# Optimization experiments

Hardware: AMD Instinct MI355X
Metric: run time of the kernel (lower is better)

Reference implementation:

```python
"""Hybrid diffusion / flow-matching backbone: one inference step for two request groups sharing the same weights.

Trunk of DEPTH post-norm (DeepNorm) layers. Layer i uses token mixer (i mod 2):
  0 -> bidirectional RWKV-7 time mixing (generalised delta rule, data-dependent decay, vector-valued
       in-context learning rate), one scan per direction with its own decay / iclr parameters, summed;
  1 -> bidirectional grouped-query attention, per-head RMS-normalised q/k, 2-D axial rotary positions on
       latent tokens (row = t // GRID_W, col = t % GRID_W), swept in 128-query blocks.
Every token mixer is followed by a PEER product-key expert-retrieval channel mixer.
Each sub-layer:  h = x * (1 + scale) + shift ;  x <- LayerNorm(ALPHA * x + gate * sublayer(h)),
(shift, scale, gate) = split(SiLU(cond) @ ada_w[i] + ada_b[i]); cond = c for latent tokens, c_ctx for context.
Context tokens read only context tokens; latent tokens read cached context tensors plus all latent tokens.

Inputs
  x_prompt   (BATCH, SEQ, D_MODEL)              context tokens of new requests (group i)
  x_sample   (DEC_BATCH, DEC_SEQ, D_MODEL)      noisy latent tokens of group ii (grid width GRID_W)
  c          (DEC_BATCH, D_MODEL)               conditioning vectors of group ii
  state_rwkv (DEC_BATCH, N_RWKV_LAYERS, 2, RWKV_HEADS, RWKV_HEAD, RWKV_HEAD)  final context scan states
             [forward, backward], state[i_value, j_key]
  cache_k    (DEC_BATCH, N_ATTN_LAYERS, PAST_LEN, KV_HEADS, HEAD_DIM)  context keys (RMS-normed, no rotary)
  cache_v    (DEC_BATCH, N_ATTN_LAYERS, PAST_LEN, KV_HEADS, HEAD_DIM)  context values
  c_ctx      (D_MODEL,)  learned constant conditioning vector of context tokens
  followed by the weights.
Output tuple
  (y_prompt       (BATCH, SEQ, D_MODEL),
   y_sample       (DEC_BATCH, DEC_SEQ, D_MODEL),
   new_state_rwkv (BATCH, N_RWKV_LAYERS, 2, RWKV_HEADS, RWKV_HEAD, RWKV_HEAD),
   new_cache_k    (BATCH, N_ATTN_LAYERS, SEQ, KV_HEADS, HEAD_DIM),
   new_cache_v    (BATCH, N_ATTN_LAYERS, SEQ, KV_HEADS, HEAD_DIM))
"""
import jax, jax.numpy as jnp
from jax import lax

D_MODEL = 1024
BATCH = 16
SEQ = 256
DEPTH = 4
DEC_BATCH = 8
DEC_SEQ = 1024
PAST_LEN = 512

GRID_W = 64
N_MIXERS = 2
N_RWKV_LAYERS = (DEPTH + 1) // 2
N_ATTN_LAYERS = DEPTH // 2
ALPHA = (2 * DEPTH) ** 0.25
BETA = (8 * DEPTH) ** -0.25
LN_EPS = 1e-5
RWKV_HEAD = 64
RWKV_HEADS = D_MODEL // RWKV_HEAD
DECAY_LORA = 64
ICLR_LORA = 64
GATE_LORA = 128
GN_EPS = RWKV_HEAD * 1e-5
HEAD_DIM = 64
N_HEADS = D_MODEL // HEAD_DIM
KV_HEADS = 4
GROUP = N_HEADS // KV_HEADS
Q_WIDTH = N_HEADS * HEAD_DIM
KV_WIDTH = KV_HEADS * HEAD_DIM
Q_BLOCK = 128
ROPE_THETA = 10000.0
ROPE_FREQS = HEAD_DIM // 4
ATTN_SCALE = HEAD_DIM ** -0.5
RMS_EPS = 1e-6
PEER_HEADS = 8
N_KEYS = 128
N_EXPERTS = N_KEYS * N_KEYS
PEER_QUERY = 256
PEER_HALF = PEER_QUERY // 2
PEER_TOPK = 16
PEER_BLOCK = 128


def residual_post_norm(x, branch, g, b):
    z = ALPHA * x.astype(jnp.float32) + branch.astype(jnp.float32)
    mu = jnp.mean(z, -1, keepdims=True)
    var = jnp.mean(jnp.square(z - mu), -1, keepdims=True)
    return ((z - mu) * lax.rsqrt(var + LN_EPS) * g + b).astype(x.dtype)


def rms_norm(x, g):
    xf = x.astype(jnp.float32)
    return (xf * lax.rsqrt(jnp.mean(xf * xf, -1, keepdims=True) + RMS_EPS) * g).astype(x.dtype)


def adaln_params(cond, w, b):
    return (jax.nn.silu(cond) @ w + b).reshape(cond.shape[0], 6, D_MODEL)


def modulate(x, shift, scale):
    return x * (1 + scale[:, None]) + shift[:, None]


def centred_shift(x):
    prev = jnp.pad(x[:, :-1], ((0, 0), (1, 0), (0, 0)))
    nxt = jnp.pad(x[:, 1:], ((0, 0), (0, 1), (0, 0)))
    return 0.5 * (prev + nxt)


def wkv_scan(r, w, k, v, kk, a, s0, reverse):
    def step(S, inp):
        r_t, w_t, k_t, v_t, kk_t, a_t = inp
        s_kk = jnp.einsum('bhij,bhj->bhi', S, kk_t)
        S = (S * w_t[:, :, None, :] - s_kk[..., None] * (kk_t * a_t)[:, :, None, :]
             + v_t[..., None] * k_t[:, :, None, :])
        return S, jnp.einsum('bhij,bhj->bhi', S, r_t)
    seq = tuple(jnp.swapaxes(t, 0, 1) for t in (r, w, k, v, kk, a))
    s_fin, y = lax.scan(step, s0, seq, reverse=reverse)
    return jnp.swapaxes(y, 0, 1), s_fin


def rwkv_time_mix(h, s0, mu, wrkv, wo, w0, w1, w2, a0, a1, a2, g1, g2, k_k, k_a, r_k, lnx_g, lnx_b):
    B, T, D = h.shape
    f32 = jnp.float32
    heads = lambda t: t.reshape(t.shape[:-1] + (RWKV_HEADS, RWKV_HEAD))
    xx = centred_shift(h) - h
    xr, xw, xk, xv, xa, xg = (h + xx * mu[m] for m in range(6))
    r = xr @ wrkv[0]
    k = xk @ wrkv[1]
    v = xv @ wrkv[2]
    wl = w0[:, None, None, :] + jnp.einsum('zbtl,zld->zbtd', jnp.tanh(jnp.einsum('btd,zdl->zbtl', xw, w1)), w2)
    decay = jnp.exp(-jnp.exp(-jax.nn.softplus(-wl.astype(f32)) - 0.5))
    a = jax.nn.sigmoid((a0[:, None, None, :] + jnp.einsum('zbtl,zld->zbtd', jnp.einsum('btd,zdl->zbtl', xa, a1), a2)).astype(f32))
    g = jax.nn.sigmoid(xg @ g1) @ g2
    kk = heads((k * k_k).astype(f32))
    kk = kk / jnp.maximum(jnp.sqrt(jnp.sum(kk * kk, -1, keepdims=True)), 1e-12)
    kd = k.astype(f32)[None] * (1 + (a - 1) * k_a.astype(f32))
    rf, vf = heads(r.astype(f32)), heads(v.astype(f32))
    s0 = s0.astype(f32)
    y_f, s_f = wkv_scan(rf, heads(decay[0]), heads(kd[0]), vf, kk, heads(a[0]), s0[:, 0], False)
    y_b, s_b = wkv_scan(rf, heads(decay[1]), heads(kd[1]), vf, kk, heads(a[1]), s0[:, 1], True)
    y = y_f + y_b
    ym = jnp.mean(y, -1, keepdims=True)
    yv = jnp.mean(jnp.square(y - ym), -1, keepdims=True)
    yn = ((y - ym) * lax.rsqrt(yv + GN_EPS)).reshape(B, T, D) * lnx_g + lnx_b
    bonus = jnp.sum(rf[None] * heads(kd) * r_k, axis=(0, -1))[..., None] * vf
    out = ((yn + bonus.reshape(B, T, D)).astype(h.dtype) * g) @ wo
    return out, jnp.stack([s_f, s_b], axis=1)


def axial_rope_angles(n):
    rows = n // GRID_W
    row = jnp.repeat(jnp.arange(rows), GRID_W).astype(jnp.float32)
    col = (jnp.arange(rows * GRID_W) % GRID_W).astype(jnp.float32)
    freqs = ROPE_THETA ** (-jnp.arange(ROPE_FREQS, dtype=jnp.float32) / ROPE_FREQS)
    ang = jnp.stack([row[:, None] * freqs, col[:, None] * freqs], axis=1)
    return jnp.cos(ang), jnp.sin(ang)


def apply_axial_rope(x, cos, sin):
    xs = x.astype(jnp.float32).reshape(x.shape[:-1] + (2, 2, ROPE_FREQS))
    bshape = (x.shape[1],) + (1,) * (x.ndim - 3) + (2, ROPE_FREQS)
    cos, sin = cos.reshape(bshape), sin.reshape(bshape)
    x1, x2 = xs[..., 0, :], xs[..., 1, :]
    out = jnp.stack([x1 * cos - x2 * sin, x2 * cos + x1 * sin], axis=-2)
    return out.reshape(x.shape).astype(x.dtype)


def attn_project(h, wqkv, qn, kn):
    B, n, _ = h.shape
    qkv = h @ wqkv
    q = rms_norm(qkv[..., :Q_WIDTH].reshape(B, n, KV_HEADS, GROUP, HEAD_DIM), qn)
    k = rms_norm(qkv[..., Q_WIDTH:Q_WIDTH + KV_WIDTH].reshape(B, n, KV_HEADS, HEAD_DIM), kn)
    v = qkv[..., Q_WIDTH + KV_WIDTH:].reshape(B, n, KV_HEADS, HEAD_DIM)
    return q, k, v


def block_attention(q, k, v):
    B, T = q.shape[:2]
    qb = jnp.moveaxis(q.reshape((B, T // Q_BLOCK, Q_BLOCK) + q.shape[2:]), 1, 0)
    def one_block(qi):
        s = jnp.einsum('bqkgd,bskd->bkgqs', qi, k).astype(jnp.float32) * ATTN_SCALE
        p = jax.nn.softmax(s, axis=-1).astype(v.dtype)
        return jnp.einsum('bkgqs,bskd->bqkgd', p, v)
    o = lax.map(one_block, qb)
    return jnp.moveaxis(o, 0, 1).reshape(q.shape)


def attention_context(h, wqkv, wo, qn, kn):
    q, k, v = attn_project(h, wqkv, qn, kn)
    o = block_attention(q, k, v)
    return o.reshape(h.shape[0], h.shape[1], Q_WIDTH) @ wo, k, v


def attention_latent(h, ctx_k, ctx_v, wqkv, wo, qn, kn):
    q, k, v = attn_project(h, wqkv, qn, kn)
    cos, sin = axial_rope_angles(h.shape[1])
    q = apply_axial_rope(q, cos, sin)
    k = apply_axial_rope(k, cos, sin)
    keys = jnp.concatenate([ctx_k.astype(k.dtype), k], axis=1)
    vals = jnp.concatenate([ctx_v.astype(v.dtype), v], axis=1)
    o = block_attention(q, keys, vals)
    return o.reshape(h.shape[0], h.shape[1], Q_WIDTH) @ wo


def peer_ffn(h, wq, sub_keys, u, v):
    B, n, D = h.shape
    x = h.reshape(B * n, D)
    q = (x @ wq).reshape(B * n, PEER_HEADS, 2, PEER_HALF)
    s = jnp.einsum('thzd,zkd->thzk', q, sub_keys).astype(jnp.float32)
    sv, si = lax.top_k(s, PEER_TOPK)
    cand = (sv[:, :, 0, :, None] + sv[:, :, 1, None, :]).reshape(B * n, PEER_HEADS, PEER_TOPK * PEER_TOPK)
    cv, ci = lax.top_k(cand, PEER_TOPK)
    i1 = jnp.take_along_axis(si[:, :, 0], ci // PEER_TOPK, axis=-1)
    i2 = jnp.take_along_axis(si[:, :, 1], ci % PEER_TOPK, axis=-1)
    idx = (i1 * N_KEYS + i2).reshape(-1, PEER_BLOCK, PEER_HEADS * PEER_TOPK)
    gate = jax.nn.softmax(cv, axis=-1).astype(x.dtype).reshape(-1, PEER_BLOCK, PEER_HEADS * PEER_TOPK)
    xb = x.reshape(-1, PEER_BLOCK, D)
    def experts(args):
        xt, it, gt = args
        act = jax.nn.gelu(jnp.einsum('tkd,td->tk', u[it], xt), approximate=False)
        return jnp.einsum('tk,tkd->td', gt * act, v[it])
    out = lax.map(experts, (xb, idx, gate))
    return out.reshape(B, n, D)


def setup_inputs(seed: int = 0) -> dict:
    key = jax.random.key(seed)
    ks = iter(jax.random.split(key, 40))
    nrm = lambda shape, scale: jax.random.normal(next(ks), shape, jnp.float32) * scale
    D = D_MODEL
    NR, NA = N_RWKV_LAYERS, N_ATTN_LAYERS
    return {
        'x_prompt': nrm((BATCH, SEQ, D), 1.0),
        'x_sample': nrm((DEC_BATCH, DEC_SEQ, D), 1.0),
        'c': nrm((DEC_BATCH, D), 1.0),
        'state_rwkv': nrm((DEC_BATCH, NR, 2, RWKV_HEADS, RWKV_HEAD, RWKV_HEAD), 1.0),
        'cache_k': nrm((DEC_BATCH, NA, PAST_LEN, KV_HEADS, HEAD_DIM), 1.0),
        'cache_v': nrm((DEC_BATCH, NA, PAST_LEN, KV_HEADS, HEAD_DIM), 1.0),
        'c_ctx': nrm((D,), 1.0),
        'ada_w': nrm((DEPTH, D, 6 * D), 0.5 * D ** -0.5),
        'ada_b': nrm((DEPTH, 6 * D), 0.02),
        'ln_g': 1.0 + nrm((DEPTH, 2, D), 0.02),
        'ln_b': nrm((DEPTH, 2, D), 0.02),
        'rwkv_mu': jax.random.uniform(next(ks), (NR, 6, D), jnp.float32),
        'rwkv_wrkv': nrm((NR, 3, D, D), D ** -0.5),
        'rwkv_wo': nrm((NR, D, D), BETA * D ** -0.5),
        'rwkv_w0': jax.random.uniform(next(ks), (NR, 2, D), jnp.float32, -6.0, -1.0),
        'rwkv_w1': nrm((NR, 2, D, DECAY_LORA), 0.1 * D ** -0.5),
        'rwkv_w2': nrm((NR, 2, DECAY_LORA, D), 0.1 * DECAY_LORA ** -0.5),
        'rwkv_a0': nrm((NR, 2, D), 0.1),
        'rwkv_a1': nrm((NR, 2, D, ICLR_LORA), 0.1 * D ** -0.5),
        'rwkv_a2': nrm((NR, 2, ICLR_LORA, D), 0.1 * ICLR_LORA ** -0.5),
        'rwkv_g1': nrm((NR, D, GATE_LORA), D ** -0.5),
        'rwkv_g2': nrm((NR, GATE_LORA, D), GATE_LORA ** -0.5),
        'rwkv_kk': 0.85 + nrm((NR, D), 0.05),
        'rwkv_ka': 1.0 + nrm((NR, D), 0.05),
        'rwkv_rk': nrm((NR, RWKV_HEADS, RWKV_HEAD), 0.1),
        'rwkv_lnx_g': 1.0 + nrm((NR, D), 0.02),
        'rwkv_lnx_b': nrm((NR, D), 0.02),
        'attn_wqkv': nrm((NA, D, Q_WIDTH + 2 * KV_WIDTH), D ** -0.5),
        'attn_wo': nrm((NA, Q_WIDTH, D), BETA * Q_WIDTH ** -0.5),
        'attn_qn': 1.0 + nrm((NA, HEAD_DIM), 0.02),
        'attn_kn': 1.0 + nrm((NA, HEAD_DIM), 0.02),
        'peer_wq': nrm((DEPTH, D, PEER_HEADS * PEER_QUERY), D ** -0.5),
        'peer_keys': nrm((DEPTH, 2, N_KEYS, PEER_HALF), PEER_HALF ** -0.5),
        'peer_u': nrm((DEPTH, N_EXPERTS, D), D ** -0.5),
        'peer_v': nrm((DEPTH, N_EXPERTS, D), BETA),
    }


def reference(x_prompt, x_sample, c, state_rwkv, cache_k, cache_v, c_ctx, ada_w, ada_b, ln_g, ln_b,
              rwkv_mu, rwkv_wrkv, rwkv_wo, rwkv_w0, rwkv_w1, rwkv_w2, rwkv_a0, rwkv_a1, rwkv_a2,
              rwkv_g1, rwkv_g2, rwkv_kk, rwkv_ka, rwkv_rk, rwkv_lnx_g, rwkv_lnx_b,
              attn_wqkv, attn_wo, attn_qn, attn_kn, peer_wq, peer_keys, peer_u, peer_v):
    xp, xs = x_prompt, x_sample
    states, keys_out, vals_out = [], [], []
    for i in range(DEPTH):
        j = i // N_MIXERS
        mod_p = adaln_params(c_ctx[None], ada_w[i], ada_b[i])
        mod_s = adaln_params(c, ada_w[i], ada_b[i])
        hp = modulate(xp, mod_p[:, 0], mod_p[:, 1])
        hs = modulate(xs, mod_s[:, 0], mod_s[:, 1])
        if i % N_MIXERS == 0:
            rw = (rwkv_mu[j], rwkv_wrkv[j], rwkv_wo[j], rwkv_w0[j], rwkv_w1[j], rwkv_w2[j],
                  rwkv_a0[j], rwkv_a1[j], rwkv_a2[j], rwkv_g1[j], rwkv_g2[j], rwkv_kk[j], rwkv_ka[j],
                  rwkv_rk[j], rwkv_lnx_g[j], rwkv_lnx_b[j])
            s_zero = jnp.zeros((xp.shape[0], 2, RWKV_HEADS, RWKV_HEAD, RWKV_HEAD), jnp.float32)
            op, s_ctx = rwkv_time_mix(hp, s_zero, *rw)
            os_, _ = rwkv_time_mix(hs, state_rwkv[:, j], *rw)
            states.append(s_ctx)
        else:
            op, kp, vp = attention_context(hp, attn_wqkv[j], attn_wo[j], attn_qn[j], attn_kn[j])
            os_ = attention_latent(hs, cache_k[:, j], cache_v[:, j], attn_wqkv[j], attn_wo[j], attn_qn[j], attn_kn[j])
            keys_out.append(kp)
            vals_out.append(vp)
        xp = residual_post_norm(xp, mod_p[:, 2][:, None] * op, ln_g[i, 0], ln_b[i, 0])
        xs = residual_post_norm(xs, mod_s[:, 2][:, None] * os_, ln_g[i, 0], ln_b[i, 0])
        hp = modulate(xp, mod_p[:, 3], mod_p[:, 4])
        hs = modulate(xs, mod_s[:, 3], mod_s[:, 4])
        fp = peer_ffn(hp, peer_wq[i], peer_keys[i], peer_u[i], peer_v[i])
        fs = peer_ffn(hs, peer_wq[i], peer_keys[i], peer_u[i], peer_v[i])
        xp = residual_post_norm(xp, mod_p[:, 5][:, None] * fp, ln_g[i, 1], ln_b[i, 1])
        xs = residual_post_norm(xs, mod_s[:, 5][:, None] * fs, ln_g[i, 1], ln_b[i, 1])
    new_state_rwkv = jnp.stack(states, axis=1)
    new_cache_k = jnp.stack(keys_out, axis=1)
    new_cache_v = jnp.stack(vals_out, axis=1)
    return (xp, xs, new_state_rwkv, new_cache_k, new_cache_v)
```

## Files before the change

kernel.hip:

```cpp
#include <hip/hip_runtime.h>
#include <hip/hip_cooperative_groups.h>
#include <stdint.h>
#include <string.h>
#include <math.h>
#include <stdio.h>

namespace cg = cooperative_groups;

typedef unsigned short bf16_t;
typedef __attribute__((ext_vector_type(8))) short bf16x8;
typedef __attribute__((ext_vector_type(4))) float f32x4;
typedef __attribute__((ext_vector_type(16))) float f32x16;

#define DEVINL __device__ __forceinline__
#define NTHREADS 512
#define NWAVES 8
#define GEMM_LDS 131072
#define SMEM_BYTES 163840
#define RW_N 3840

#define DM 1024
#define TCTX 4096
#define TLAT 8192
#define TT 12288
#define ALPHA_F 1.681792830507429f
#define LN_EPS_F 1e-5f
#define GN_EPS_F 6.4e-4f
#define RMS_EPS_F 1e-6f
#define QSCALE_F (0.125f * 1.4426950408889634f)

#define OUT_Y 0
#define OUT_STATE 12582912
#define OUT_CK 16777216
#define OUT_CV 18874368

struct Params {
  const float* in[35];
  float* out;
  float* mod;
  float* rope;
  bf16_t* rwkv_in_t;
  bf16_t* w2t;
  bf16_t* a2t;
  bf16_t* g2t;
  bf16_t* rwkv_wo_t;
  bf16_t* attn_wqkv_t;
  bf16_t* attn_wo_t;
  bf16_t* wq_t;
  bf16_t* keysb;
  bf16_t* ub;
  bf16_t* vb;
  float* uinv;
  float* vinv;
  bf16_t* Klat;
  bf16_t* VlatT;
  bf16_t* Kctx;
  bf16_t* VctxT;
  float* xbuf;
  float* zbuf;
  bf16_t* hbuf;
  bf16_t* abuf;
  char* U1;
  char* U2;
  char* U3;
  int* pidx;
  float* pgate;
  double freqs[16];
  unsigned* bar;
  int use_cg_sync;
  int pad0;
};

DEVINL int lane_id() { return (int)__builtin_amdgcn_mbcnt_hi(~0u, __builtin_amdgcn_mbcnt_lo(~0u, 0u)); }
DEVINL int tidx(int gwid) {
  int t = gwid * 64 + lane_id(); asm volatile("" : "+v"(t)); return t;
}
typedef __bf16 bf16v2_ __attribute__((ext_vector_type(2)));
typedef float f32v2_ __attribute__((ext_vector_type(2)));
DEVINL unsigned cvt_pk_bf16_(float lo, float hi) { f32v2_ v = {lo, hi}; bf16v2_ r = __builtin_convertvector(v, bf16v2_); return __builtin_bit_cast(unsigned, r); }
DEVINL bf16_t f2bf(float f) { return (bf16_t)(cvt_pk_bf16_(f, f) & 0xFFFFu); }
DEVINL float bf2f(bf16_t h) { return __uint_as_float(((unsigned)h) << 16); }
DEVINL unsigned pack2(float a, float b) { return cvt_pk_bf16_(a, b); }
DEVINL float bflo(unsigned u) { return __uint_as_float(u << 16); }
DEVINL float bfhi(unsigned u) { return __uint_as_float(u & 0xFFFF0000u); }

DEVINL unsigned umax_(unsigned a, unsigned b) { return a > b ? a : b; }
DEVINL unsigned umin_(unsigned a, unsigned b) { return a < b ? a : b; }
#define DPP_QP_1032 0xB1
#define DPP_QP_2301 0x4E
#define DPP_ROW_HALF_MIRROR 0x141
#define DPP_ROW_MIRROR 0x140
DEVINL unsigned row_max_u(unsigned v) {
  v = umax_(v, (unsigned)__builtin_amdgcn_update_dpp(0, (int)v, DPP_QP_1032, 0xf, 0xf, true));
  v = umax_(v, (unsigned)__builtin_amdgcn_update_dpp(0, (int)v, DPP_QP_2301, 0xf, 0xf, true));
  v = umax_(v, (unsigned)__builtin_amdgcn_update_dpp(0, (int)v, DPP_ROW_HALF_MIRROR, 0xf, 0xf, true));
  v = umax_(v, (unsigned)__builtin_amdgcn_update_dpp(0, (int)v, DPP_ROW_MIRROR, 0xf, 0xf, true));
  return v;
}
DEVINL float row_max_f(float v) {
  v = fmaxf(v, __int_as_float(__builtin_amdgcn_update_dpp(0, __float_as_int(v), DPP_QP_1032, 0xf, 0xf, true)));
  v = fmaxf(v, __int_as_float(__builtin_amdgcn_update_dpp(0, __float_as_int(v), DPP_QP_2301, 0xf, 0xf, true)));
  v = fmaxf(v, __int_as_float(__builtin_amdgcn_update_dpp(0, __float_as_int(v), DPP_ROW_HALF_MIRROR, 0xf, 0xf, true)));
  v = fmaxf(v, __int_as_float(__builtin_amdgcn_update_dpp(0, __float_as_int(v), DPP_ROW_MIRROR, 0xf, 0xf, true)));
  return v;
}
DEVINL float row_sum_f(float v) {
  v += __int_as_float(__builtin_amdgcn_update_dpp(0, __float_as_int(v), DPP_QP_1032, 0xf, 0xf, true));
  v += __int_as_float(__builtin_amdgcn_update_dpp(0, __float_as_int(v), DPP_QP_2301, 0xf, 0xf, true));
  v += __int_as_float(__builtin_amdgcn_update_dpp(0, __float_as_int(v), DPP_ROW_HALF_MIRROR, 0xf, 0xf, true));
  v += __int_as_float(__builtin_amdgcn_update_dpp(0, __float_as_int(v), DPP_ROW_MIRROR, 0xf, 0xf, true));
  return v;
}
DEVINL float rdl(float v, int l) { return __int_as_float(__builtin_amdgcn_readlane(__float_as_int(v), l)); }
DEVINL float wave_sum(float v) { const float r = row_sum_f(v); return (rdl(r, 0) + rdl(r, 16)) + (rdl(r, 32) + rdl(r, 48)); }
DEVINL float wave_max(float v) { const float r = row_max_f(v); return fmaxf(fmaxf(rdl(r, 0), rdl(r, 16)), fmaxf(rdl(r, 32), rdl(r, 48))); }
DEVINL float grp16_sum(float v) {
#pragma unroll
  for (int o = 8; o > 0; o >>= 1) v += __shfl_xor(v, o);
  return v;
}
DEVINL unsigned wave_max_u(unsigned v) {
#pragma unroll
  for (int o = 32; o > 0; o >>= 1) { unsigned t = (unsigned)__shfl_xor((int)v, o); v = v > t ? v : t; }
  return v;
}
DEVINL float sigmoidf_(float x) { return 1.0f / (1.0f + __expf(-x)); }
DEVINL float tanhf_(float x) { float e = __expf(-2.0f * fabsf(x)); float t = (1.0f - e) / (1.0f + e); return x < 0 ? -t : t; }
DEVINL unsigned ordf(float f) { unsigned u = __float_as_uint(f); return (u & 0x80000000u) ? ~u : (u | 0x80000000u); }

DEVINL int cond_of_row(int row) { return row < TCTX ? 8 : ((row - TCTX) >> 10); }


namespace pg8 {
#define PG8_LAS __attribute__((address_space(3)))
typedef unsigned u32x4 __attribute__((ext_vector_type(4)));
constexpr int BM = 256, BK = 64, HALF = 128, HTB = HALF * BK * 2, STAGE_BYTES = 8 * HTB, NXCD = 8, WGM = 8;
DEVINL int lds_byte(int r, int c) { const int st = (r >> 4) * 2 + (c >> 5), rr = r & 15, cc = c & 31, ob = rr * 64 + cc * 2; return st * 1024 + (ob ^ (((ob >> 9) & 1) << 5)); }
DEVINL void stage_rc(int b, int& R, int& C) { const int st = b / 1024, sb = b % 1024, swz = sb ^ (((sb >> 9) & 1) << 5); R = (st >> 1) * 16 + swz / 64; C = (st & 1) * 32 + (swz % 64) / 2; }
DEVINL int perm32(int rho) { const int n = rho >> 4, i = rho & 15; return 8 * (i >> 2) + 4 * n + (i & 3); }
struct Unit { int pm, pn; };
struct StaticOrder {
  int nM, nN, nwg, G, c;
  DEVINL void init(int M, int N, int G_, int c_) { nM = M / BM; nN = N / BM; nwg = nM * nN; G = G_; c = c_; }
  DEVINL bool next(int i, Unit& u) const {
    const long L = (long)i * G + c; if (L >= nwg) return false;
    int wgid = (int)L; { const int q = nwg / NXCD, r = nwg % NXCD, xcd = wgid % NXCD, off = wgid / NXCD; wgid = (xcd < r ? xcd * (q + 1) : r * (q + 1) + (xcd - r) * q) + off; }
    const int nig = WGM * nN, gid = wgid / nig, fm = gid * WGM, gsz = (nM - fm) < WGM ? (nM - fm) : WGM;
    u.pm = fm + ((wgid % nig) % gsz); u.pn = (wgid % nig) / gsz; return true;
  }
};
DEVINL unsigned cvt_pk_bf16(float lo, float hi) { return cvt_pk_bf16_(lo, hi); }

template <class Epi, class ASel>
DEVINL void gemm_phase(PG8_LAS unsigned char* lds, const ASel& asel, const bf16_t* Bt, const int K, const StaticOrder& S, const Epi& E, int gwid) {
  const int tid = tidx(gwid), wid = __builtin_amdgcn_readfirstlane(tid >> 6), lane = tid & 63, wr = wid >> 2, wc = wid & 3, fr = lane & 15, fq = lane >> 4;
  const int nt = K / BK;
  unsigned voffA[2], voffB[2];
#pragma unroll
  for (int i = 0; i < 2; ++i) { int R, C; stage_rc(tid * 16 + i * 8192, R, C); const int Rb = Epi::PERM ? ((R & ~31) + perm32(R & 31)) : R;
    voffA[i] = (unsigned)(R * K + C) * 2u; voffB[i] = (unsigned)(Rb * K + C) * 2u; }
  const size_t kstep = (size_t)(BK * 2);
  const size_t hstep = (size_t)HALF * K * 2;
  const size_t tstep = 2 * hstep;
  const unsigned ldsw = (unsigned)wid * 1024u;
  const int aoff = lds_byte(wr * 64 + fr, fq * 8), boff = lds_byte(wc * 32 + fr, fq * 8);
#define PG8_SA(b, h) (((b) * 2 + (h)) * HTB)
#define PG8_SB(b, h) ((4 + (b) * 2 + (h)) * HTB)
#define PG8_STAGE(bufoff, gbase, voff) do { _Pragma("unroll") for (int _i = 0; _i < 2; ++_i) \
    __builtin_amdgcn_global_load_lds((const unsigned*)((const char*)(gbase) + (voff)[_i]), (PG8_LAS unsigned*)(lds + (bufoff) + ldsw + _i * 8192), 16, 0, 0); } while (0)
#define PG8_LDA(dst, b, h) do { _Pragma("unroll") for (int m = 0; m < 4; ++m) _Pragma("unroll") for (int k = 0; k < 2; ++k) dst[m][k] = *(const PG8_LAS bf16x8*)(lds + PG8_SA(b, h) + aoff + m * 2048 + k * 1024); } while (0)
#define PG8_LDB(dst, b, h) do { _Pragma("unroll") for (int n = 0; n < 2; ++n) _Pragma("unroll") for (int k = 0; k < 2; ++k) dst[n][k] = *(const PG8_LAS bf16x8*)(lds + PG8_SB(b, h) + boff + n * 2048 + k * 1024); } while (0)
#define PG8_MMA(ai, bj, At, Bt_) do { __builtin_amdgcn_s_setprio(1); _Pragma("unroll") for (int m = 0; m < 4; ++m) _Pragma("unroll") for (int n = 0; n < 2; ++n) _Pragma("unroll") for (int k = 0; k < 2; ++k) \
    acc[ai][bj][m][n] = __builtin_amdgcn_mfma_f32_16x16x32_bf16(Bt_[n][k], At[m][k], acc[ai][bj][m][n], 0, 0, 0); __builtin_amdgcn_s_setprio(0); } while (0)
#define PG8_WAIT_V(n) asm volatile("s_waitcnt vmcnt(" #n ")" ::: "memory")
#define PG8_WAIT_L(n) asm volatile("s_waitcnt lgkmcnt(" #n ")" ::: "memory")
#define PG8_BAR __builtin_amdgcn_s_barrier()
#define PG8_SCHED __builtin_amdgcn_sched_barrier(0)
  Unit cur, nxt; int ui = 0;
  if (!S.next(0, cur)) return;
  f32x4 acc[2][2][4][2];
#pragma unroll
  for (int a = 0; a < 2; ++a)
#pragma unroll
    for (int b = 0; b < 2; ++b)
#pragma unroll
      for (int m = 0; m < 4; ++m)
#pragma unroll
        for (int n = 0; n < 2; ++n) acc[a][b][m][n] = (f32x4){0.f, 0.f, 0.f, 0.f};
  bf16x8 At[4][2], B0[2][2], B1[2][2];
  const char* cA = asel(cur.pn) + (size_t)cur.pm * tstep; const char* cB = (const char*)Bt + (size_t)cur.pn * tstep;
  PG8_STAGE(PG8_SB(0, 0), cB, voffB); PG8_STAGE(PG8_SA(0, 0), cA, voffA); PG8_STAGE(PG8_SB(0, 1), cB + hstep, voffB); PG8_STAGE(PG8_SA(0, 1), cA + hstep, voffA);
  if (wr == 1) PG8_BAR;
  PG8_WAIT_V(4); PG8_BAR;
  PG8_STAGE(PG8_SB(1, 0), cB + kstep, voffB); PG8_STAGE(PG8_SA(1, 0), cA + kstep, voffA); PG8_STAGE(PG8_SB(1, 1), cB + hstep + kstep, voffB);
  PG8_WAIT_V(6); PG8_BAR;
  for (;;) {
    const bool has_next = S.next(ui + 1, nxt);
    const char* nA = has_next ? asel(nxt.pn) + (size_t)nxt.pm * tstep : cA; const char* nB = has_next ? (const char*)Bt + (size_t)nxt.pn * tstep : cB;
    for (int t = 0; t < nt; t += 2) {
      const bool last = (t == nt - 2);
      const char* a1 = cA + (size_t)(t + 1) * kstep;
      const char* a2 = last ? nA : cA + (size_t)(t + 2) * kstep; const char* b2 = last ? nB : cB + (size_t)(t + 2) * kstep;
      const char* a3 = a2 + kstep; const char* b3 = b2 + kstep;
      PG8_LDB(B0, 0, 0); PG8_SCHED; PG8_LDA(At, 0, 0); PG8_STAGE(PG8_SA(1, 1), a1 + hstep, voffA);
      PG8_WAIT_L(8); PG8_BAR; PG8_WAIT_L(0); PG8_MMA(0, 0, At, B0); PG8_BAR; PG8_SCHED;
      PG8_LDB(B1, 0, 1); PG8_STAGE(PG8_SB(0, 0), b2, voffB);
      PG8_BAR; PG8_WAIT_L(0); PG8_MMA(0, 1, At, B1); PG8_BAR;
      PG8_LDA(At, 0, 1); PG8_STAGE(PG8_SA(0, 0), a2, voffA);
      PG8_BAR; PG8_WAIT_L(0); PG8_MMA(1, 0, At, B0); PG8_BAR; PG8_SCHED;
      PG8_STAGE(PG8_SB(0, 1), b2 + hstep, voffB);
      PG8_WAIT_V(6); PG8_BAR; PG8_MMA(1, 1, At, B1); PG8_BAR;
      PG8_LDB(B0, 1, 0); PG8_SCHED; PG8_LDA(At, 1, 0); PG8_STAGE(PG8_SA(0, 1), a2 + hstep, voffA);
      PG8_WAIT_L(8); PG8_BAR; PG8_WAIT_L(0); PG8_MMA(0, 0, At, B0); PG8_BAR; PG8_SCHED;
      PG8_LDB(B1, 1, 1); PG8_STAGE(PG8_SB(1, 0), b3, voffB);
      PG8_BAR; PG8_WAIT_L(0); PG8_MMA(0, 1, At, B1); PG8_BAR;
      PG8_LDA(At, 1, 1); PG8_STAGE(PG8_SA(1, 0), a3, voffA);
      PG8_BAR; PG8_WAIT_L(0); PG8_MMA(1, 0, At, B0); PG8_BAR; PG8_SCHED;
      PG8_STAGE(PG8_SB(1, 1), b3 + hstep, voffB);
      PG8_WAIT_V(6); PG8_BAR; PG8_MMA(1, 1, At, B1); PG8_BAR;
    }
    E(acc, cur, wr, wc, fr, fq);
    if (!has_next) break;
#pragma unroll
    for (int a = 0; a < 2; ++a)
#pragma unroll
      for (int b = 0; b < 2; ++b)
#pragma unroll
        for (int m = 0; m < 4; ++m)
#pragma unroll
          for (int n = 0; n < 2; ++n) acc[a][b][m][n] = (f32x4){0.f, 0.f, 0.f, 0.f};
    cur = nxt; cA = nA; cB = nB; ++ui;
  }
  PG8_WAIT_V(0);
  if (wr == 0) PG8_BAR;
  PG8_BAR;
#undef PG8_SA
#undef PG8_SB
#undef PG8_STAGE
#undef PG8_LDA
#undef PG8_LDB
#undef PG8_MMA
#undef PG8_WAIT_V
#undef PG8_WAIT_L
#undef PG8_BAR
#undef PG8_SCHED
}
struct ASelOne { const char* A; DEVINL const char* operator()(int) const { return A; } };
}

DEVINL void gemm_tile_128(const bf16_t* __restrict__ A, int lda, const bf16_t* __restrict__ Bt, int ldb, int K,
                          char* smem_half, f32x4 (&acc)[4][4], int gwid) {
  const int tid = tidx(gwid) & 255, wid = tid >> 6, lane = tid & 63;
  const int wr = wid >> 1, wc = wid & 1, fr = lane & 15, fq = lane >> 4;
  char* SA = smem_half;
  char* SB = smem_half + 8192;
#pragma unroll
  for (int m = 0; m < 4; ++m)
#pragma unroll
    for (int n = 0; n < 4; ++n) acc[m][n] = (f32x4){0.f, 0.f, 0.f, 0.f};
  for (int k0 = 0; k0 < K; k0 += 32) {
#pragma unroll
    for (int i = 0; i < 2; ++i) {
      int b = tid * 16 + i * 4096;
      int r = b >> 6, c = (b & 63) >> 1;
      __builtin_amdgcn_global_load_lds((const unsigned*)(A + (size_t)r * lda + k0 + c), (unsigned*)(SA + b), 16, 0, 0);
      __builtin_amdgcn_global_load_lds((const unsigned*)(Bt + (size_t)r * ldb + k0 + c), (unsigned*)(SB + b), 16, 0, 0);
    }
    asm volatile("s_waitcnt vmcnt(0)" ::: "memory");
    __syncthreads();
    bf16x8 a[4], b[4];
#pragma unroll
    for (int m = 0; m < 4; ++m) a[m] = *reinterpret_cast<const bf16x8*>(SA + (wr * 64 + m * 16 + fr) * 64 + fq * 16);
#pragma unroll
    for (int n = 0; n < 4; ++n) b[n] = *reinterpret_cast<const bf16x8*>(SB + (wc * 64 + n * 16 + fr) * 64 + fq * 16);
#pragma unroll
    for (int m = 0; m < 4; ++m)
#pragma unroll
      for (int n = 0; n < 4; ++n) acc[m][n] = __builtin_amdgcn_mfma_f32_16x16x32_bf16(a[m], b[n], acc[m][n], 0, 0, 0);
    __syncthreads();
  }
}

#define GEMM_LANE_VARS \
  const int tid = tidx(gwid) & 255, wid = tid >> 6, lane = tid & 63; \
  const int wr = wid >> 1, wc = wid & 1, fr = lane & 15, fq = lane >> 4; \
  (void)tid; (void)wid; (void)lane; (void)wr; (void)wc; (void)fr; (void)fq;

DEVINL void get_tjob(const Params& p, int ji, const float*& src, bf16_t*& dst, int& K, int& N) {
  if (ji < 28) {
    int j = ji / 14, s = ji % 14;
    bf16_t* rw = p.rwkv_in_t + (size_t)j * RW_N * 1024;
    if (s < 3) { src = p.in[12] + ((size_t)(j * 3 + s) << 20); dst = rw + ((size_t)s << 20); K = 1024; N = 1024; }
    else if (s < 5) { int z = s - 3; src = p.in[15] + (size_t)(j * 2 + z) * 65536; dst = rw + (size_t)(3072 + z * 64) * 1024; K = 1024; N = 64; }
    else if (s < 7) { int z = s - 5; src = p.in[18] + (size_t)(j * 2 + z) * 65536; dst = rw + (size_t)(3328 + z * 64) * 1024; K = 1024; N = 64; }
    else if (s == 7) { src = p.in[20] + (size_t)j * 131072; dst = rw + (size_t)3584 * 1024; K = 1024; N = 128; }
    else if (s < 10) { int z = s - 8; src = p.in[16] + (size_t)(j * 2 + z) * 65536; dst = p.w2t + (size_t)(j * 2 + z) * 65536; K = 64; N = 1024; }
    else if (s < 12) { int z = s - 10; src = p.in[19] + (size_t)(j * 2 + z) * 65536; dst = p.a2t + (size_t)(j * 2 + z) * 65536; K = 64; N = 1024; }
    else if (s == 12) { src = p.in[21] + (size_t)j * 131072; dst = p.g2t + (size_t)j * 131072; K = 128; N = 1024; }
    else { src = p.in[13] + ((size_t)j << 20); dst = p.rwkv_wo_t + ((size_t)j << 20); K = 1024; N = 1024; }
  } else if (ji < 32) {
    int j = (ji - 28) >> 1, s = (ji - 28) & 1;
    if (s == 0) { src = p.in[27] + (size_t)j * 1024 * 1536; dst = p.attn_wqkv_t + (size_t)j * 1536 * 1024; K = 1024; N = 1536; }
    else { src = p.in[28] + ((size_t)j << 20); dst = p.attn_wo_t + ((size_t)j << 20); K = 1024; N = 1024; }
  } else {
    int i = ji - 32;
    src = p.in[31] + (size_t)i * 1024 * 2048; dst = p.wq_t + (size_t)i * 2048 * 1024; K = 1024; N = 2048;
  }
}

DEVINL void sincos_d(double x, float& c, float& s) {
  const double TWO_PI = 6.283185307179586476925;
  double r = x - TWO_PI * rint(x / TWO_PI);
  double r2 = r * r;
  double ts = r, tc = 1.0, ss = r, cs = 1.0;
#pragma unroll 1
  for (int n = 1; n <= 14; ++n) {
    tc = -tc * r2 / (double)((2 * n - 1) * (2 * n));
    ts = -ts * r2 / (double)((2 * n) * (2 * n + 1));
    cs += tc; ss += ts;
  }
  c = (float)cs; s = (float)ss;
}

DEVINL void phase_prep(const Params& p, int w, int nw, char* smem, int gwid) {
  const int tid = tidx(gwid);
  {
    float (*tile)[65] = reinterpret_cast<float (*)[65]>(smem);
    int toff = 0;
    for (int ji = 0; ji < 36; ++ji) {
      const float* src; bf16_t* dst; int K, N;
      get_tjob(p, ji, src, dst, K, N);
      const int tn = N >> 6, nt = (K >> 6) * tn;
      int t0 = (w - (toff % nw) + nw) % nw;
      for (int t = t0; t < nt; t += nw) {
        const int k0 = (t / tn) << 6, n0 = (t % tn) << 6;
#pragma unroll
        for (int i = 0; i < 2; ++i) {
          int r = (tid >> 4) + 32 * i, c = (tid & 15) * 4;
          float4 v = *reinterpret_cast<const float4*>(src + (size_t)(k0 + r) * N + n0 + c);
          tile[r][c] = v.x; tile[r][c + 1] = v.y; tile[r][c + 2] = v.z; tile[r][c + 3] = v.w;
        }
        __syncthreads();
        {
          int q = tid;
          int n = q >> 3, kc = (q & 7) * 8;
          uint4 o;
          o.x = pack2(tile[kc + 0][n], tile[kc + 1][n]);
          o.y = pack2(tile[kc + 2][n], tile[kc + 3][n]);
          o.z = pack2(tile[kc + 4][n], tile[kc + 5][n]);
          o.w = pack2(tile[kc + 6][n], tile[kc + 7][n]);
          *reinterpret_cast<uint4*>(dst + (size_t)(n0 + n) * K + k0 + kc) = o;
        }
        __syncthreads();
      }
      toff += nt;
    }
  }
  const size_t gtid = (size_t)w * NTHREADS + tid, gn = (size_t)nw * NTHREADS;
  {
    const int lane = tid & 63;
    const int gw2 = w * NWAVES + (tid >> 6), ngw2 = nw * NWAVES;
    unsigned char* u4 = reinterpret_cast<unsigned char*>(p.ub);
    unsigned char* v4 = reinterpret_cast<unsigned char*>(p.vb);
    unsigned char* usc = u4 + (size_t)65536 * 512;
    unsigned char* vsc = v4 + (size_t)65536 * 512;
    for (int r = gw2; r < 2 * 65536; r += ngw2) {
      const bool isv = r >= 65536;
      const int row = isv ? r - 65536 : r;
      const float* srow = (isv ? p.in[34] : p.in[33]) + (size_t)row * 1024 + lane * 16;
      float x[16];
#pragma unroll
      for (int q = 0; q < 4; ++q) { const float4 v = reinterpret_cast<const float4*>(srow)[q]; x[q * 4] = v.x; x[q * 4 + 1] = v.y; x[q * 4 + 2] = v.z; x[q * 4 + 3] = v.w; }
      float mx = 0.f;
#pragma unroll
      for (int q = 0; q < 16; ++q) mx = fmaxf(mx, fabsf(x[q]));
      mx = fmaxf(mx, __shfl_xor(mx, 1));
      const unsigned yb = __float_as_uint(mx * (1.0f / 6.0f));
      unsigned eb = ((yb >> 23) & 0xFFu) + ((yb & 0x7FFFFFu) ? 1u : 0u);
      eb = eb < 1u ? 1u : (eb > 254u ? 254u : eb);
      if (mx == 0.f) eb = 127u;
      const float inv = __uint_as_float((254u - eb) << 23);
      unsigned w0 = 0, w1 = 0;
#define Q4(q) w0 = __builtin_amdgcn_cvt_scalef32_pk_fp4_f32(w0, x[2 * q] * inv, x[2 * q + 1] * inv, 1.0f, q); \
               w1 = __builtin_amdgcn_cvt_scalef32_pk_fp4_f32(w1, x[8 + 2 * q] * inv, x[8 + 2 * q + 1] * inv, 1.0f, q);
      Q4(0) Q4(1) Q4(2) Q4(3)
#undef Q4
      uint2 o2; o2.x = w0; o2.y = w1;
      *reinterpret_cast<uint2*>((isv ? v4 : u4) + (size_t)row * 512 + lane * 8) = o2;
      if ((lane & 1) == 0) {
        const int b = lane >> 1;
        if (isv) vsc[(size_t)row * 32 + b] = (unsigned char)eb;
        else usc[(size_t)row * 32 + (b & 3) * 8 + (b >> 2)] = (unsigned char)eb;
      }
    }
    const size_t gtid0 = (size_t)w * NTHREADS + tid, gn0 = (size_t)nw * NTHREADS;
    const size_t nk8 = (size_t)4 * 2 * 128 * 128 / 8;
    for (size_t i = gtid0; i < nk8; i += gn0) {
      const float4* su = reinterpret_cast<const float4*>(p.in[32]) + i * 2;
      float4 a = su[0], b = su[1];
      uint4 o; o.x = pack2(a.x, a.y); o.y = pack2(a.z, a.w); o.z = pack2(b.x, b.y); o.w = pack2(b.z, b.w);
      reinterpret_cast<uint4*>(p.keysb)[i] = o;
    }
  }
  {
    const size_t nk = (size_t)8 * 2 * 512 * 4 * 64;
    for (size_t i = gtid; i < nk; i += gn) {
      int d = i & 63, kvh = (i >> 6) & 3, s = (i >> 8) & 511, j = (i >> 17) & 1, b = (int)(i >> 18);
      p.Klat[((size_t)((j * 8 + b) * 4 + kvh) * 1536 + s) * 64 + d] = f2bf(p.in[4][i]);
      p.VlatT[((size_t)((j * 8 + b) * 4 + kvh) * 64 + d) * 1536 + s] = f2bf(p.in[5][i]);
    }
  }
  for (size_t i = gtid; i < 1024; i += gn) {
    int pos = (int)(i >> 4), f = (int)(i & 15);
    float c, s; sincos_d((double)pos * p.freqs[f], c, s);
    p.rope[i * 2] = c; p.rope[i * 2 + 1] = s;
  }
  {
    const size_t n4 = (size_t)TT * DM / 4, nc4 = (size_t)TCTX * DM / 4;
    for (size_t i = gtid; i < n4; i += gn) {
      float4 v = (i < nc4) ? reinterpret_cast<const float4*>(p.in[0])[i] : reinterpret_cast<const float4*>(p.in[1])[i - nc4];
      reinterpret_cast<float4*>(p.xbuf)[i] = v;
    }
  }
  {
    float* sc = reinterpret_cast<float*>(smem);
    float* red = sc + 9 * 1024;
    bool loaded = false;
    for (int item = w; item < 384; item += nw) {
      if (!loaded) {
        __syncthreads();
        for (int e = tid; e < 9 * 1024; e += NTHREADS) {
          int c = e >> 10, d = e & 1023;
          float v = (c < 8) ? p.in[2][c * 1024 + d] : p.in[6][d];
          sc[e] = v / (1.0f + __expf(-v));
        }
        __syncthreads();
        loaded = true;
      }
      const int i = item / 96, cc = item % 96;
      const int col = cc * 64 + (tid & 63), ks = tid >> 6;
      float acc[9];
#pragma unroll
      for (int c = 0; c < 9; ++c) acc[c] = 0.f;
      const float* wp = p.in[7] + (size_t)i * 1024 * 6144 + col;
      for (int d0 = ks * 128; d0 < ks * 128 + 128; d0 += 16) {
        float wv[16];
#pragma unroll
        for (int u = 0; u < 16; ++u) wv[u] = wp[(size_t)(d0 + u) * 6144];
#pragma unroll
        for (int u = 0; u < 16; ++u)
#pragma unroll
          for (int c = 0; c < 9; ++c) acc[c] += sc[c * 1024 + d0 + u] * wv[u];
      }
#pragma unroll
      for (int c = 0; c < 9; ++c) red[(ks * 9 + c) * 64 + (tid & 63)] = acc[c];
      __syncthreads();
      for (int o = tid; o < 576; o += NTHREADS) {
        int c = o >> 6, cl = o & 63;
        float s = 0.f;
#pragma unroll
        for (int k2 = 0; k2 < 8; ++k2) s += red[(k2 * 9 + c) * 64 + cl];
        int n = cc * 64 + cl;
        p.mod[((size_t)i * 9 + c) * 6144 + n] = s + p.in[8][i * 6144 + n];
      }
      __syncthreads();
    }
  }
}

DEVINL void phase_r1(const Params& p, int layer, int w, int nw, int gwid) {
  const int j = layer >> 1;
  const int lane = tidx(gwid) & 63;
  const int gw = w * NWAVES + (tidx(gwid) >> 6), ngw = nw * NWAVES;
  bf16_t* A6 = reinterpret_cast<bf16_t*>(p.U1);
  const float* mu = p.in[11] + (size_t)j * 6 * 1024;
  for (int row = gw; row < TT; row += ngw) {
    int t, Tlen;
    if (row < TCTX) { t = row & 255; Tlen = 256; } else { t = (row - TCTX) & 1023; Tlen = 1024; }
    const int cond = cond_of_row(row);
    const float* sh = p.mod + ((size_t)layer * 9 + cond) * 6144;
    const float* sc = sh + 1024;
    const bool hasp = t > 0, hasn = t < Tlen - 1;
#pragma unroll
    for (int k = 0; k < 4; ++k) {
      const int col = k * 256 + lane * 4;
      const float4 xc = *reinterpret_cast<const float4*>(p.xbuf + (size_t)row * DM + col);
      float4 xp = make_float4(0, 0, 0, 0), xn = make_float4(0, 0, 0, 0);
      if (hasp) xp = *reinterpret_cast<const float4*>(p.xbuf + (size_t)(row - 1) * DM + col);
      if (hasn) xn = *reinterpret_cast<const float4*>(p.xbuf + (size_t)(row + 1) * DM + col);
      const float4 s4 = *reinterpret_cast<const float4*>(sh + col);
      const float4 c4 = *reinterpret_cast<const float4*>(sc + col);
      float h[4], xx[4];
      const float xcv[4] = {xc.x, xc.y, xc.z, xc.w}, xpv[4] = {xp.x, xp.y, xp.z, xp.w}, xnv[4] = {xn.x, xn.y, xn.z, xn.w};
      const float shv[4] = {s4.x, s4.y, s4.z, s4.w}, scv[4] = {c4.x, c4.y, c4.z, c4.w};
#pragma unroll
      for (int e = 0; e < 4; ++e) {
        float g = 1.0f + scv[e];
        h[e] = xcv[e] * g + shv[e];
        float hp = hasp ? (xpv[e] * g + shv[e]) : 0.f;
        float hn = hasn ? (xnv[e] * g + shv[e]) : 0.f;
        xx[e] = 0.5f * (hp + hn) - h[e];
      }
#pragma unroll
      for (int m = 0; m < 6; ++m) {
        const float4 m4 = *reinterpret_cast<const float4*>(mu + m * 1024 + col);
        uint2 o;
        o.x = pack2(h[0] + xx[0] * m4.x, h[1] + xx[1] * m4.y);
        o.y = pack2(h[2] + xx[2] * m4.z, h[3] + xx[3] * m4.w);
        *reinterpret_cast<uint2*>(A6 + ((size_t)m * TT + row) * DM + col) = o;
      }
    }
  }
}

#define U1_AA_OFF ((size_t)2 * TT * DM * 4)
#define U1_GG_OFF (U1_AA_OFF + (size_t)2 * TT * DM * 2)

struct ASelR2 {
  const char* A6;
  DEVINL const char* operator()(int pn) const {
    const int idx = pn < 12 ? (pn >> 2) : (pn - 9);
    const int m = (0x541320 >> (4 * idx)) & 7;
    return A6 + (size_t)m * TT * DM * 2;
  }
};
struct EpiR2 {
  static constexpr bool PERM = true;
  bf16_t *rb, *lw;
  DEVINL void operator()(const f32x4 (&acc)[2][2][4][2], const pg8::Unit& u, int wr, int wc, int fr, int fq) const {
    const int row0 = u.pm * 256 + wr * 64 + fr;
    const int pn = u.pn;
    if (pn < 12) {
      bf16_t* dst = rb + (size_t)(pn >> 2) * TT * DM;
      const int col0 = (pn & 3) * 256 + wc * 32 + 8 * fq;
#pragma unroll
      for (int ai = 0; ai < 2; ++ai)
#pragma unroll
        for (int m = 0; m < 4; ++m) {
          bf16_t* rowp = dst + (size_t)(row0 + ai * 128 + m * 16) * DM + col0;
#pragma unroll
          for (int bj = 0; bj < 2; ++bj) {
            const f32x4 v0 = acc[ai][bj][m][0], v1 = acc[ai][bj][m][1];
            pg8::u32x4 o; o.x = pg8::cvt_pk_bf16(v0[0], v0[1]); o.y = pg8::cvt_pk_bf16(v0[2], v0[3]); o.z = pg8::cvt_pk_bf16(v1[0], v1[1]); o.w = pg8::cvt_pk_bf16(v1[2], v1[3]);
            *reinterpret_cast<pg8::u32x4*>(rowp + bj * 128) = o;
          }
        }
    } else {
      bf16_t* dst = lw + (size_t)(pn - 12) * TT * 128;
      const int col0 = wc * 32 + 8 * fq;
      const float kx = (pn == 12 ? 2.0f : 1.0f) * 1.4426950408889634f, ka = pn == 12 ? 2.0f : 1.0f, kb = pn == 12 ? -1.0f : 0.0f;
#pragma unroll
      for (int ai = 0; ai < 2; ++ai)
#pragma unroll
        for (int m = 0; m < 4; ++m) {
          f32x4 v0 = acc[ai][0][m][0], v1 = acc[ai][0][m][1];
          if (pn != 13) {
#pragma unroll
            for (int e = 0; e < 4; ++e) {
              const float s0 = __builtin_amdgcn_rcpf(1.0f + __builtin_amdgcn_exp2f(-kx * v0[e]));
              const float s1 = __builtin_amdgcn_rcpf(1.0f + __builtin_amdgcn_exp2f(-kx * v1[e]));
              v0[e] = ka * s0 + kb; v1[e] = ka * s1 + kb;
            }
          }
          asm volatile("" ::: "memory");
          pg8::u32x4 o; o.x = pg8::cvt_pk_bf16(v0[0], v0[1]); o.y = pg8::cvt_pk_bf16(v0[2], v0[3]); o.z = pg8::cvt_pk_bf16(v1[0], v1[1]); o.w = pg8::cvt_pk_bf16(v1[2], v1[3]);
          *reinterpret_cast<pg8::u32x4*>(dst + (size_t)(row0 + ai * 128 + m * 16) * 128 + col0) = o;
        }
    }
  }
};
DEVINL void phase_r2(const Params& p, int layer, int w, int nw, char* smem, int gwid) {
  const int j = layer >> 1;
  bf16_t* rb = reinterpret_cast<bf16_t*>(p.U2);
  EpiR2 E;
  E.rb = rb; E.lw = p.abuf;
  ASelR2 as; as.A6 = p.U1;
  pg8::StaticOrder S; S.init(TT, RW_N, nw, w);
  pg8::gemm_phase<EpiR2, ASelR2>((PG8_LAS unsigned char*)smem, as, p.rwkv_in_t + (size_t)j * RW_N * 1024, 1024, S, E, gwid);
}

DEVINL void phase_r3(const Params& p, int layer, int w, int nw, char* smem, int gwid) {
  const int j = layer >> 1;
  GEMM_LANE_VARS
  const int half = tidx(gwid) >> 8;
  char* sh = smem + half * 16384;
  const bf16_t* lw = p.abuf;
  const bf16_t* la = lw + (size_t)TT * 128;
  const bf16_t* lg = la + (size_t)TT * 128;
  float* wdec = reinterpret_cast<float*>(p.U1);
  bf16_t* aa = reinterpret_cast<bf16_t*>(p.U1 + U1_AA_OFF);
  bf16_t* gg = reinterpret_cast<bf16_t*>(p.U1 + U1_GG_OFF);
  const int NTILES = 96 * 40;
  for (int it = 0; it * nw * 2 < NTILES; ++it) {
    int tile = (it * nw + w) * 2 + half;
    const bool valid = tile < NTILES;
    if (!valid) tile = 0;
    const int ct = tile / 96, rt = tile % 96;
    const int job = ct >> 3, nt = ct & 7;
    const int row0 = rt * 128, col0 = nt * 128;
    f32x4 acc[4][4];
    if (job < 2) {
      const int z = job;
      gemm_tile_128(lw + (size_t)row0 * 128 + z * 64, 128, p.w2t + (size_t)(j * 2 + z) * 65536 + (size_t)col0 * 64, 64, 64, sh, acc, gwid);
      if (valid) {
        const float* w0 = p.in[14] + (size_t)(j * 2 + z) * 1024;
#pragma unroll
        for (int m = 0; m < 4; ++m)
#pragma unroll
          for (int n = 0; n < 4; ++n)
#pragma unroll
            for (int jj = 0; jj < 4; ++jj) {
              int row = row0 + wr * 64 + m * 16 + fq * 4 + jj, col = col0 + wc * 64 + n * 16 + fr;
              float wl = acc[m][n][jj] + w0[col];
              wdec[((size_t)z * TT + row) * DM + col] = __expf(-0.6065306597126334f * sigmoidf_(wl));
            }
      }
    } else if (job < 4) {
      const int z = job - 2;
      gemm_tile_128(la + (size_t)row0 * 128 + z * 64, 128, p.a2t + (size_t)(j * 2 + z) * 65536 + (size_t)col0 * 64, 64, 64, sh, acc, gwid);
      if (valid) {
        const float* a0 = p.in[17] + (size_t)(j * 2 + z) * 1024;
#pragma unroll
        for (int m = 0; m < 4; ++m)
#pragma unroll
          for (int n = 0; n < 4; ++n)
#pragma unroll
            for (int jj = 0; jj < 4; ++jj) {
              int row = row0 + wr * 64 + m * 16 + fq * 4 + jj, col = col0 + wc * 64 + n * 16 + fr;
              aa[((size_t)z * TT + row) * DM + col] = f2bf(sigmoidf_(acc[m][n][jj] + a0[col]));
            }
      }
    } else {
      gemm_tile_128(lg + (size_t)row0 * 128, 128, p.g2t + (size_t)j * 131072 + (size_t)col0 * 128, 128, 128, sh, acc, gwid);
      if (valid) {
#pragma unroll
        for (int m = 0; m < 4; ++m)
#pragma unroll
          for (int n = 0; n < 4; ++n)
#pragma unroll
            for (int jj = 0; jj < 4; ++jj) {
              int row = row0 + wr * 64 + m * 16 + fq * 4 + jj, col = col0 + wc * 64 + n * 16 + fr;
              gg[(size_t)row * DM + col] = f2bf(acc[m][n][jj]);
            }
      }
    }
  }
  {
    const int l64 = tidx(gwid) & 63;
    const int gw = w * NWAVES + (tidx(gwid) >> 6), ngw = nw * NWAVES;
    const bf16_t* kb = reinterpret_cast<const bf16_t*>(p.U2) + (size_t)TT * DM;
    bf16_t* kkb = reinterpret_cast<bf16_t*>(p.U2) + (size_t)3 * TT * DM;
    const float* k_k = p.in[22] + j * 1024;
    for (int row = gw; row < TT; row += ngw) {
#pragma unroll
      for (int k = 0; k < 4; ++k) {
        const int col = k * 256 + l64 * 4;
        const uint2 k2 = *reinterpret_cast<const uint2*>(kb + (size_t)row * DM + col);
        const float4 kk4 = *reinterpret_cast<const float4*>(k_k + col);
        float v0 = bflo(k2.x) * kk4.x, v1 = bfhi(k2.x) * kk4.y, v2 = bflo(k2.y) * kk4.z, v3 = bfhi(k2.y) * kk4.w;
        float ss = grp16_sum(v0 * v0 + v1 * v1 + v2 * v2 + v3 * v3);
        float inv = 1.0f / fmaxf(sqrtf(ss), 1e-12f);
        uint2 o; o.x = pack2(v0 * inv, v1 * inv); o.y = pack2(v2 * inv, v3 * inv);
        *reinterpret_cast<uint2*>(kkb + (size_t)row * DM + col) = o;
      }
    }
  }
}

typedef __attribute__((ext_vector_type(4))) short bf16x4;
#define R4_WAVE_LDS 36864
DEVINL unsigned short bfbits(float f) { return f2bf(f); }
DEVINL bf16x4 pack4(float a, float b, float c, float d) {
  union { bf16x4 v; unsigned u[2]; } r; r.u[0] = pack2(a, b); r.u[1] = pack2(c, d); return r.v;
}
DEVINL void phase_r4(const Params& p, int layer, int w, int nw, char* smem, int gwid) {
  const int j = layer >> 1;
  const int lane = tidx(gwid) & 63, wid = __builtin_amdgcn_readfirstlane(tidx(gwid) >> 6);
  const int fr = lane & 15, fq = lane >> 4;
  if (wid >= 3) return;
  const bf16_t* rb = reinterpret_cast<const bf16_t*>(p.U2);
  const bf16_t* kb = rb + (size_t)TT * DM;
  const bf16_t* vb = kb + (size_t)TT * DM;
  const bf16_t* kkb = vb + (size_t)TT * DM;
  const float* wdec = reinterpret_cast<const float*>(p.U1);
  const bf16_t* aa = reinterpret_cast<const bf16_t*>(p.U1 + U1_AA_OFF);
  float* yout = reinterpret_cast<float*>(p.U3);
  char* wl = smem + wid * R4_WAVE_LDS;
  bf16_t* khR = reinterpret_cast<bf16_t*>(wl);
  bf16_t* ahR = khR + 1024;
  bf16_t* qhR = ahR + 1024;
  bf16_t* rhR = qhR + 1024;
  bf16_t* qhT = rhR + 1024;
  bf16_t* AtT = qhT + 1024;
  bf16_t* KtT = AtT + 1024;
  bf16_t* vT = KtT + 1024;
  float* NfT = reinterpret_cast<float*>(vT + 1024);
  float* WCf = NfT + 256;
  bf16_t* TTl = reinterpret_cast<bf16_t*>(WCf + 64);
  bf16_t* AkqR = TTl + 256;
  bf16_t* GR = AkqR + 256;
  bf16_t* QpR = khR;
  char* rawb = wl + 20480;
  const bf16_t* rawR = reinterpret_cast<const bf16_t*>(rawb);
  const bf16_t* rawK = rawR + 1024;
  const bf16_t* rawKK = rawK + 1024;
  const bf16_t* rawA = rawKK + 1024;
  const bf16_t* rawV = rawA + 1024;
  const float* rawW = reinterpret_cast<const float*>(rawb + 10240);
  {
    const int c = w + nw * wid;
    if (c >= 768) return;
    int seq, h, z;
    if (c < 256) { seq = 16 + (c >> 5); h = (c >> 1) & 15; z = c & 1; }
    else { int cc = c - 256; seq = cc >> 5; h = (cc >> 1) & 15; z = cc & 1; }
    const int Tlen = seq < 16 ? 256 : 1024;
    const int base = seq < 16 ? seq * 256 : TCTX + (seq - 16) * 1024;
    const int colb = h * 64;
    const float kal = p.in[23][j * 1024 + colb + lane];
    f32x4 ST[4][4];
    if (seq >= 16) {
      const float* s0 = p.in[3] + ((((size_t)(seq - 16) * 2 + j) * 2 + z) * 16 + h) * 4096;
#pragma unroll
      for (int b = 0; b < 4; ++b)
#pragma unroll
        for (int nb = 0; nb < 4; ++nb) ST[b][nb] = *reinterpret_cast<const f32x4*>(s0 + (size_t)(16 * nb + fr) * 64 + 16 * b + 4 * fq);
    } else {
#pragma unroll
      for (int b = 0; b < 4; ++b)
#pragma unroll
        for (int nb = 0; nb < 4; ++nb) ST[b][nb] = (f32x4){0.f, 0.f, 0.f, 0.f};
    }
#define R4_DMA(t0_) do { \
      _Pragma("unroll") for (int i_ = 0; i_ < 2; ++i_) { \
        const int t_ = (t0_) + 8 * i_ + (lane >> 3); \
        const int row_ = base + (z == 0 ? t_ : (Tlen - 1 - t_)); \
        const size_t o_ = (size_t)row_ * DM + colb + (lane & 7) * 8; \
        __builtin_amdgcn_global_load_lds((const unsigned*)(rb + o_), (unsigned*)(rawb + i_ * 1024 + lane * 16), 16, 0, 0); \
        __builtin_amdgcn_global_load_lds((const unsigned*)(kb + o_), (unsigned*)(rawb + 2048 + i_ * 1024 + lane * 16), 16, 0, 0); \
        __builtin_amdgcn_global_load_lds((const unsigned*)(kkb + o_), (unsigned*)(rawb + 4096 + i_ * 1024 + lane * 16), 16, 0, 0); \
        __builtin_amdgcn_global_load_lds((const unsigned*)(aa + (size_t)z * TT * DM + o_), (unsigned*)(rawb + 6144 + i_ * 1024 + lane * 16), 16, 0, 0); \
        __builtin_amdgcn_global_load_lds((const unsigned*)(vb + o_), (unsigned*)(rawb + 8192 + i_ * 1024 + lane * 16), 16, 0, 0); \
      } \
      _Pragma("unroll") for (int i_ = 0; i_ < 4; ++i_) { \
        const int t_ = (t0_) + 4 * i_ + (lane >> 4); \
        const int row_ = base + (z == 0 ? t_ : (Tlen - 1 - t_)); \
        __builtin_amdgcn_global_load_lds((const unsigned*)(wdec + ((size_t)z * TT + row_) * DM + colb + (lane & 15) * 4), (unsigned*)(rawb + 10240 + i_ * 1024 + lane * 16), 16, 0, 0); \
      } } while (0)
    R4_DMA(0);
#pragma unroll 1
    for (int t0 = 0; t0 < Tlen; t0 += 16) {
      asm volatile("s_waitcnt vmcnt(0)" ::: "memory");
      __builtin_amdgcn_wave_barrier();
      {
        float wx[16];
#pragma unroll
        for (int t = 0; t < 16; ++t) wx[t] = rawW[t * 64 + lane];
        float WCl = 1.0f;
#pragma unroll
        for (int t = 0; t < 16; ++t) WCl *= wx[t];
        WCf[lane] = WCl;
        float Wc = 1.0f;
#pragma unroll
        for (int tp = 0; tp < 8; ++tp) {
          float at2[2], kt2[2], qh2[2];
          unsigned vb2[2];
#pragma unroll
          for (int u = 0; u < 2; ++u) {
            const int t = tp * 2 + u;
            const float rr = bf2f(rawR[t * 64 + lane]), kx = bf2f(rawK[t * 64 + lane]), kkx = bf2f(rawKK[t * 64 + lane]);
            const float ax = bf2f(rawA[t * 64 + lane]);
            vb2[u] = rawV[t * 64 + lane];
            const float kd = kx * (1.0f + (ax - 1.0f) * kal);
            const float kka = kkx * ax;
            const float qh = Wc * kkx;
            Wc *= wx[t];
            const float rh = Wc * rr;
            const float iw = __builtin_amdgcn_rcpf(Wc);
            const float kh = kd * iw, ah = kka * iw;
            khR[t * 64 + lane] = f2bf(kh); ahR[t * 64 + lane] = f2bf(ah);
            qhR[t * 64 + lane] = f2bf(qh); rhR[t * 64 + lane] = f2bf(rh);
            at2[u] = ah * WCl; kt2[u] = kh * WCl; qh2[u] = qh;
          }
          *reinterpret_cast<unsigned*>(AtT + lane * 16 + tp * 2) = pack2(at2[0], at2[1]);
          *reinterpret_cast<unsigned*>(KtT + lane * 16 + tp * 2) = pack2(kt2[0], kt2[1]);
          *reinterpret_cast<unsigned*>(qhT + lane * 16 + tp * 2) = pack2(qh2[0], qh2[1]);
          *reinterpret_cast<unsigned*>(vT + lane * 16 + tp * 2) = vb2[0] | (vb2[1] << 16);
        }
      }
      asm volatile("s_waitcnt lgkmcnt(0)" ::: "memory");
      if (t0 + 16 < Tlen) R4_DMA(t0 + 16);
      __builtin_amdgcn_wave_barrier();
      f32x4 Akq = {0.f, 0.f, 0.f, 0.f}, Aaq = Akq, Akr = Akq, Aar = Akq;
      {
#pragma unroll
        for (int ks = 0; ks < 2; ++ks) {
          const bf16x8 khA = *reinterpret_cast<const bf16x8*>(khR + fr * 64 + ks * 32 + fq * 8);
          const bf16x8 ahA = *reinterpret_cast<const bf16x8*>(ahR + fr * 64 + ks * 32 + fq * 8);
          const bf16x8 qhB = *reinterpret_cast<const bf16x8*>(qhR + fr * 64 + ks * 32 + fq * 8);
          const bf16x8 rhB = *reinterpret_cast<const bf16x8*>(rhR + fr * 64 + ks * 32 + fq * 8);
          Akq = __builtin_amdgcn_mfma_f32_16x16x32_bf16(khA, qhB, Akq, 0, 0, 0);
          Aaq = __builtin_amdgcn_mfma_f32_16x16x32_bf16(ahA, qhB, Aaq, 0, 0, 0);
          Akr = __builtin_amdgcn_mfma_f32_16x16x32_bf16(khA, rhB, Akr, 0, 0, 0);
          Aar = __builtin_amdgcn_mfma_f32_16x16x32_bf16(ahA, rhB, Aar, 0, 0, 0);
        }
#pragma unroll
        for (int e = 0; e < 4; ++e) {
          const int s = 4 * fq + e;
          if (!(s < fr)) { Akq[e] = 0.f; Aaq[e] = 0.f; }
          if (!(s <= fr)) { Akr[e] = 0.f; Aar[e] = 0.f; }
        }
      }
      __builtin_amdgcn_wave_barrier();
      *reinterpret_cast<f32x4*>(NfT + fr * 16 + 4 * fq) = Aaq;
#pragma unroll
      for (int e = 0; e < 4; ++e) AkqR[(4 * fq + e) * 16 + fr] = f2bf(Akq[e]);
      __builtin_amdgcn_wave_barrier();
      {
        float Tr[16];
#pragma unroll
        for (int t = 0; t < 16; ++t) {
          float acc = (fr == t) ? 1.0f : 0.0f;
#pragma unroll
          for (int x = 0; x < t; ++x) acc -= Tr[x] * NfT[t * 16 + x];
          Tr[t] = acc;
        }
        if (fq == 0) {
#pragma unroll
          for (int t = 0; t < 16; ++t) TTl[t * 16 + fr] = f2bf(Tr[t]);
        }
      }
      __builtin_amdgcn_wave_barrier();
      const bf16x4 Tb = *reinterpret_cast<const bf16x4*>(TTl + fr * 16 + fq * 4);
      f32x4 G;
      {
        const bf16x4 AkqA = *reinterpret_cast<const bf16x4*>(AkqR + fr * 16 + fq * 4);
        G = __builtin_amdgcn_mfma_f32_16x16x16bf16_1k(AkqA, Tb, (f32x4){0.f, 0.f, 0.f, 0.f}, 0, 0, 0);
#pragma unroll
        for (int b = 0; b < 4; ++b) {
          const bf16x4 qa = *reinterpret_cast<const bf16x4*>(qhT + (16 * b + fr) * 16 + fq * 4);
          const f32x4 qp = __builtin_amdgcn_mfma_f32_16x16x16bf16_1k(qa, Tb, (f32x4){0.f, 0.f, 0.f, 0.f}, 0, 0, 0);
          *reinterpret_cast<bf16x4*>(QpR + fr * 64 + 16 * b + 4 * fq) = pack4(qp[0], qp[1], qp[2], qp[3]);
        }
#pragma unroll
        for (int e = 0; e < 4; ++e) GR[(4 * fq + e) * 16 + fr] = f2bf(G[e]);
      }
      __builtin_amdgcn_wave_barrier();
      f32x4 H, Zb[4];
      {
        const bf16x4 GA = *reinterpret_cast<const bf16x4*>(GR + fr * 16 + fq * 4);
        const bf16x4 AarB = pack4(Aar[0], Aar[1], Aar[2], Aar[3]);
        const f32x4 hm = __builtin_amdgcn_mfma_f32_16x16x16bf16_1k(GA, AarB, (f32x4){0.f, 0.f, 0.f, 0.f}, 0, 0, 0);
        H = Akr - hm;
#pragma unroll
        for (int b = 0; b < 4; ++b) {
          const bf16x4 AtB = *reinterpret_cast<const bf16x4*>(AtT + (16 * b + fr) * 16 + fq * 4);
          const f32x4 zm = __builtin_amdgcn_mfma_f32_16x16x16bf16_1k(GA, AtB, (f32x4){0.f, 0.f, 0.f, 0.f}, 0, 0, 0);
          const bf16x4 ktv = *reinterpret_cast<const bf16x4*>(KtT + (16 * b + fr) * 16 + fq * 4);
          union { bf16x4 v; unsigned short s[4]; } ku; ku.v = ktv;
          Zb[b][0] = bf2f(ku.s[0]) - zm[0]; Zb[b][1] = bf2f(ku.s[1]) - zm[1]; Zb[b][2] = bf2f(ku.s[2]) - zm[2]; Zb[b][3] = bf2f(ku.s[3]) - zm[3];
        }
      }
      bf16x8 QpA[2], rhA[2], AY, AS[4];
      {
#pragma unroll
        for (int ks = 0; ks < 2; ++ks) {
          union { bf16x8 v; bf16x4 h[2]; } u1, u2;
          u1.h[0] = *reinterpret_cast<const bf16x4*>(QpR + fr * 64 + 32 * ks + 4 * fq);
          u1.h[1] = *reinterpret_cast<const bf16x4*>(QpR + fr * 64 + 32 * ks + 16 + 4 * fq);
          u2.h[0] = *reinterpret_cast<const bf16x4*>(rhR + fr * 64 + 32 * ks + 4 * fq);
          u2.h[1] = *reinterpret_cast<const bf16x4*>(rhR + fr * 64 + 32 * ks + 16 + 4 * fq);
          QpA[ks] = u1.v; rhA[ks] = u2.v;
        }
        {
          union { bf16x8 v; bf16x4 h[2]; } u;
          u.h[0] = pack4(Aar[0], Aar[1], Aar[2], Aar[3]); u.h[1] = pack4(H[0], H[1], H[2], H[3]);
          AY = u.v;
        }
#pragma unroll
        for (int b = 0; b < 4; ++b) {
          union { bf16x8 v; bf16x4 h[2]; } u;
          u.h[0] = *reinterpret_cast<const bf16x4*>(AtT + (16 * b + fr) * 16 + fq * 4);
          u.h[1] = pack4(Zb[b][0], Zb[b][1], Zb[b][2], Zb[b][3]);
          AS[b] = u.v;
        }
      }
#pragma unroll
      for (int nb = 0; nb < 4; ++nb) {
        bf16x8 Bhi[2];
#pragma unroll
        for (int ks = 0; ks < 2; ++ks) {
          union { bf16x8 v; unsigned u[4]; } hi;
          hi.u[0] = pack2(ST[2 * ks][nb][0], ST[2 * ks][nb][1]); hi.u[1] = pack2(ST[2 * ks][nb][2], ST[2 * ks][nb][3]);
          hi.u[2] = pack2(ST[2 * ks + 1][nb][0], ST[2 * ks + 1][nb][1]); hi.u[3] = pack2(ST[2 * ks + 1][nb][2], ST[2 * ks + 1][nb][3]);
          Bhi[ks] = hi.v;
        }
        f32x4 P = {0.f, 0.f, 0.f, 0.f}, R = {0.f, 0.f, 0.f, 0.f};
        P = __builtin_amdgcn_mfma_f32_16x16x32_bf16(QpA[0], Bhi[0], P, 0, 0, 0);
        P = __builtin_amdgcn_mfma_f32_16x16x32_bf16(QpA[1], Bhi[1], P, 0, 0, 0);
        R = __builtin_amdgcn_mfma_f32_16x16x32_bf16(rhA[0], Bhi[0], R, 0, 0, 0);
        R = __builtin_amdgcn_mfma_f32_16x16x32_bf16(rhA[1], Bhi[1], R, 0, 0, 0);
        bf16x8 X;
        {
          union { bf16x8 v; bf16x4 h[2]; } u;
          u.h[0] = pack4(-P[0], -P[1], -P[2], -P[3]);
          u.h[1] = *reinterpret_cast<const bf16x4*>(vT + (16 * nb + fr) * 16 + fq * 4);
          X = u.v;
        }
        const f32x4 Y = __builtin_amdgcn_mfma_f32_16x16x32_bf16(AY, X, R, 0, 0, 0);
#pragma unroll
        for (int e = 0; e < 4; ++e) {
          const int t = t0 + 4 * fq + e;
          const int row = base + (z == 0 ? t : (Tlen - 1 - t));
          yout[((size_t)z * TT + row) * DM + colb + 16 * nb + fr] = Y[e];
        }
#pragma unroll
        for (int b = 0; b < 4; ++b) {
          const f32x4 wcv = *reinterpret_cast<const f32x4*>(WCf + 16 * b + 4 * fq);
          ST[b][nb] = __builtin_amdgcn_mfma_f32_16x16x32_bf16(AS[b], X, ST[b][nb] * wcv, 0, 0, 0);
        }
        __builtin_amdgcn_sched_barrier(0);
      }
    }
    if (seq < 16) {
      const int l2 = tidx(gwid) & 63, fr2 = l2 & 15, fq2 = l2 >> 4;
      float* so = p.out + OUT_STATE + ((((size_t)seq * 2 + j) * 2 + z) * 16 + h) * 4096;
#pragma unroll
      for (int b = 0; b < 4; ++b)
#pragma unroll
        for (int nb = 0; nb < 4; ++nb) *reinterpret_cast<f32x4*>(so + (size_t)(16 * nb + fr2) * 64 + 16 * b + 4 * fq2) = ST[b][nb];
    }
  }
}

DEVINL void phase_r5(const Params& p, int layer, int w, int nw, int gwid) {
  const int j = layer >> 1;
  const int lane = tidx(gwid) & 63;
  const int gw = w * NWAVES + (tidx(gwid) >> 6), ngw = nw * NWAVES;
  const bf16_t* rb = reinterpret_cast<const bf16_t*>(p.U2);
  const bf16_t* kb = rb + (size_t)TT * DM;
  const bf16_t* vb = kb + (size_t)TT * DM;
  const bf16_t* aa = reinterpret_cast<const bf16_t*>(p.U1 + U1_AA_OFF);
  const bf16_t* gg = reinterpret_cast<const bf16_t*>(p.U1 + U1_GG_OFF);
  const float* yin = reinterpret_cast<const float*>(p.U3);
  const float* ka = p.in[23] + j * 1024;
  const float* rk = p.in[24] + j * 1024;
  const float* lg = p.in[25] + j * 1024;
  const float* lb = p.in[26] + j * 1024;
  for (int row = gw; row < TT; row += ngw) {
#pragma unroll
    for (int k = 0; k < 4; ++k) {
      const int col = k * 256 + lane * 4;
      const size_t o = (size_t)row * DM + col;
      const float4 yf = *reinterpret_cast<const float4*>(yin + o);
      const float4 yb = *reinterpret_cast<const float4*>(yin + (size_t)TT * DM + o);
      const uint2 r2 = *reinterpret_cast<const uint2*>(rb + o);
      const uint2 k2 = *reinterpret_cast<const uint2*>(kb + o);
      const uint2 v2 = *reinterpret_cast<const uint2*>(vb + o);
      const uint2 a02 = *reinterpret_cast<const uint2*>(aa + o);
      const uint2 a12 = *reinterpret_cast<const uint2*>(aa + (size_t)TT * DM + o);
      const uint2 g2 = *reinterpret_cast<const uint2*>(gg + o);
      const float4 ka4 = *reinterpret_cast<const float4*>(ka + col);
      const float4 rk4 = *reinterpret_cast<const float4*>(rk + col);
      const float4 lg4 = *reinterpret_cast<const float4*>(lg + col);
      const float4 lb4 = *reinterpret_cast<const float4*>(lb + col);
      float y[4] = {yf.x + yb.x, yf.y + yb.y, yf.z + yb.z, yf.w + yb.w};
      float r[4] = {bflo(r2.x), bfhi(r2.x), bflo(r2.y), bfhi(r2.y)};
      float kx[4] = {bflo(k2.x), bfhi(k2.x), bflo(k2.y), bfhi(k2.y)};
      float v[4] = {bflo(v2.x), bfhi(v2.x), bflo(v2.y), bfhi(v2.y)};
      float a0[4] = {bflo(a02.x), bfhi(a02.x), bflo(a02.y), bfhi(a02.y)};
      float a1[4] = {bflo(a12.x), bfhi(a12.x), bflo(a12.y), bfhi(a12.y)};
      float g[4] = {bflo(g2.x), bfhi(g2.x), bflo(g2.y), bfhi(g2.y)};
      float kav[4] = {ka4.x, ka4.y, ka4.z, ka4.w}, rkv[4] = {rk4.x, rk4.y, rk4.z, rk4.w};
      float lgv[4] = {lg4.x, lg4.y, lg4.z, lg4.w}, lbv[4] = {lb4.x, lb4.y, lb4.z, lb4.w};
      float sm = y[0] + y[1] + y[2] + y[3];
      sm = grp16_sum(sm);
      const float mean = sm * (1.0f / 64.0f);
      float sv = 0.f, sb = 0.f;
#pragma unroll
      for (int e = 0; e < 4; ++e) {
        float d = y[e] - mean; sv += d * d;
        float kd0 = kx[e] * (1.0f + (a0[e] - 1.0f) * kav[e]);
        float kd1 = kx[e] * (1.0f + (a1[e] - 1.0f) * kav[e]);
        sb += r[e] * (kd0 + kd1) * rkv[e];
      }
      sv = grp16_sum(sv); sb = grp16_sum(sb);
      const float rstd = rsqrtf(sv * (1.0f / 64.0f) + GN_EPS_F);
      float o4[4];
#pragma unroll
      for (int e = 0; e < 4; ++e) {
        float yn = (y[e] - mean) * rstd * lgv[e] + lbv[e];
        o4[e] = (yn + sb * v[e]) * g[e];
      }
      uint2 oo; oo.x = pack2(o4[0], o4[1]); oo.y = pack2(o4[2], o4[3]);
      *reinterpret_cast<uint2*>(p.abuf + o) = oo;
    }
  }
}

struct EpiWO {
  static constexpr bool PERM = false;
  const float* x; const float* mod; float* z; int layer;
  DEVINL void operator()(const f32x4 (&acc)[2][2][4][2], const pg8::Unit& u, int wr, int wc, int fr, int fq) const {
    const int row0 = u.pm * 256 + wr * 64 + fr, col0 = u.pn * 256 + wc * 32 + 4 * fq;
    const float* gate = mod + ((size_t)layer * 9 + cond_of_row(u.pm * 256)) * 6144 + 2 * 1024;
    f32x4 gv[2][2];
#pragma unroll
    for (int bj = 0; bj < 2; ++bj)
#pragma unroll
      for (int n = 0; n < 2; ++n) gv[bj][n] = *reinterpret_cast<const f32x4*>(gate + col0 + bj * 128 + n * 16);
#pragma unroll
    for (int ai = 0; ai < 2; ++ai)
#pragma unroll
      for (int m = 0; m < 4; ++m) {
        const size_t off = (size_t)(row0 + ai * 128 + m * 16) * DM + col0;
#pragma unroll
        for (int bj = 0; bj < 2; ++bj)
#pragma unroll
          for (int n = 0; n < 2; ++n) {
            const f32x4 xv = *reinterpret_cast<const f32x4*>(x + off + bj * 128 + n * 16);
            *reinterpret_cast<f32x4*>(z + off + bj * 128 + n * 16) = ALPHA_F * xv + gv[bj][n] * acc[ai][bj][m][n];
          }
        asm volatile("" ::: "memory");
      }
  }
};
DEVINL void phase_wo(const Params& p, int layer, int w, int nw, char* smem, int gwid) {
  const int j = layer >> 1;
  const bf16_t* Wt = ((layer & 1) ? p.attn_wo_t : p.rwkv_wo_t) + ((size_t)j << 20);
  EpiWO E; E.x = p.xbuf; E.mod = p.mod; E.z = p.zbuf; E.layer = layer;
  pg8::ASelOne as; as.A = (const char*)p.abuf;
  pg8::StaticOrder S; S.init(TT, 1024, nw, w);
  pg8::gemm_phase<EpiWO, pg8::ASelOne>((PG8_LAS unsigned char*)smem, as, Wt, 1024, S, E, gwid);
}

DEVINL void phase_ln1(const Params& p, int layer, int w, int nw, int gwid) {
  const int lane = tidx(gwid) & 63;
  const int gw = w * NWAVES + (tidx(gwid) >> 6), ngw = nw * NWAVES;
  const float* lng = p.in[9] + (size_t)(layer * 2 + 0) * 1024;
  const float* lnb = p.in[10] + (size_t)(layer * 2 + 0) * 1024;
  for (int row = gw; row < TT; row += ngw) {
    const float* md = p.mod + ((size_t)layer * 9 + cond_of_row(row)) * 6144;
    float4 z[4];
    float s = 0.f;
#pragma unroll
    for (int k = 0; k < 4; ++k) {
      z[k] = *reinterpret_cast<const float4*>(p.zbuf + (size_t)row * DM + k * 256 + lane * 4);
      s += z[k].x + z[k].y + z[k].z + z[k].w;
    }
    const float mean = wave_sum(s) * (1.0f / 1024.0f);
    float sv = 0.f;
#pragma unroll
    for (int k = 0; k < 4; ++k) {
      float a = z[k].x - mean, b = z[k].y - mean, c = z[k].z - mean, d = z[k].w - mean;
      sv += a * a + b * b + c * c + d * d;
    }
    const float rstd = rsqrtf(wave_sum(sv) * (1.0f / 1024.0f) + LN_EPS_F);
#pragma unroll
    for (int k = 0; k < 4; ++k) {
      const int col = k * 256 + lane * 4;
      const float4 g4 = *reinterpret_cast<const float4*>(lng + col);
      const float4 b4 = *reinterpret_cast<const float4*>(lnb + col);
      const float4 sh = *reinterpret_cast<const float4*>(md + 3 * 1024 + col);
      const float4 sc = *reinterpret_cast<const float4*>(md + 4 * 1024 + col);
      float4 x1;
      x1.x = (z[k].x - mean) * rstd * g4.x + b4.x;
      x1.y = (z[k].y - mean) * rstd * g4.y + b4.y;
      x1.z = (z[k].z - mean) * rstd * g4.z + b4.z;
      x1.w = (z[k].w - mean) * rstd * g4.w + b4.w;
      *reinterpret_cast<float4*>(p.xbuf + (size_t)row * DM + col) = x1;
      uint2 o;
      o.x = pack2(x1.x * (1.0f + sc.x) + sh.x, x1.y * (1.0f + sc.y) + sh.y);
      o.y = pack2(x1.z * (1.0f + sc.z) + sh.z, x1.w * (1.0f + sc.w) + sh.w);
      *reinterpret_cast<uint2*>(p.hbuf + (size_t)row * DM + col) = o;
    }
  }
}

struct EpiBf16 {
  static constexpr bool PERM = true;
  bf16_t* O; int ldc;
  DEVINL void operator()(const f32x4 (&acc)[2][2][4][2], const pg8::Unit& u, int wr, int wc, int fr, int fq) const {
    const int row0 = u.pm * 256 + wr * 64 + fr, col0 = u.pn * 256 + wc * 32 + 8 * fq;
#pragma unroll
    for (int ai = 0; ai < 2; ++ai)
#pragma unroll
      for (int m = 0; m < 4; ++m) {
        bf16_t* rowp = O + (size_t)(row0 + ai * 128 + m * 16) * ldc + col0;
#pragma unroll
        for (int bj = 0; bj < 2; ++bj) {
          const f32x4 v0 = acc[ai][bj][m][0], v1 = acc[ai][bj][m][1];
          pg8::u32x4 o; o.x = pg8::cvt_pk_bf16(v0[0], v0[1]); o.y = pg8::cvt_pk_bf16(v0[2], v0[3]); o.z = pg8::cvt_pk_bf16(v1[0], v1[1]); o.w = pg8::cvt_pk_bf16(v1[2], v1[3]);
          *reinterpret_cast<pg8::u32x4*>(rowp + bj * 128) = o;
        }
      }
  }
};

DEVINL void phase_p1(const Params& p, int layer, int w, int nw, char* smem, int gwid) {
  EpiBf16 E; E.O = reinterpret_cast<bf16_t*>(p.U1); E.ldc = 2048;
  pg8::ASelOne as; as.A = (const char*)p.hbuf;
  pg8::StaticOrder S; S.init(TT, 2048, nw, w);
  pg8::gemm_phase<EpiBf16, pg8::ASelOne>((PG8_LAS unsigned char*)smem, as, p.wq_t + (size_t)layer * 2048 * 1024, 1024, S, E, gwid);
}

#define U1_S_OFF ((size_t)TT * 2048 * 2)
DEVINL void phase_p2(const Params& p, int layer, int w, int nw, char* smem, int gwid) {
  GEMM_LANE_VARS
  const int half = tidx(gwid) >> 8;
  char* sh = smem + half * 16384;
  const bf16_t* qb = reinterpret_cast<const bf16_t*>(p.U1);
  float* sb = reinterpret_cast<float*>(p.U1 + U1_S_OFF);
  const int NTILES = 96 * 16;
  for (int it = 0; it * nw * 2 < NTILES; ++it) {
    int tile = (it * nw + w) * 2 + half;
    const bool valid = tile < NTILES;
    if (!valid) tile = 0;
    const int ct = tile / 96, rt = tile % 96;
    const int row0 = rt * 128;
    const int z = ct & 1;
    f32x4 acc[4][4];
    gemm_tile_128(qb + (size_t)row0 * 2048 + ct * 128, 2048, p.keysb + (size_t)(layer * 2 + z) * 16384, 128, 128, sh, acc, gwid);
    if (valid) {
#pragma unroll
      for (int m = 0; m < 4; ++m)
#pragma unroll
        for (int n = 0; n < 4; ++n)
#pragma unroll
          for (int jj = 0; jj < 4; ++jj) {
            int row = row0 + wr * 64 + m * 16 + fq * 4 + jj, col = wc * 64 + n * 16 + fr;
            sb[(size_t)row * 2048 + ct * 128 + col] = acc[m][n][jj];
          }
    }
  }
}

DEVINL float unordf(unsigned u) { return __uint_as_float((u & 0x80000000u) ? (u ^ 0x80000000u) : ~u); }
#define CSWAP(a, b) { const unsigned _hi = umax_(a, b), _lo = umin_(a, b); a = _hi; b = _lo; }
DEVINL void slot_ij(int s, int& i, int& j) {
  if (s < 16) { i = 0; j = s; }
  else if (s < 24) { i = 1; j = s - 16; }
  else if (s < 29) { i = 2; j = s - 24; }
  else if (s < 33) { i = 3; j = s - 29; }
  else if (s < 36) { i = 4; j = s - 33; }
  else if (s < 42) { i = 5 + ((s - 36) >> 1); j = (s - 36) & 1; }
  else { i = s - 34; j = 0; }
}
DEVINL void phase_p3(const Params& p, int layer, int w, int nw, char* smem, int gwid) {
  const int lane = tidx(gwid) & 63, wid = tidx(gwid) >> 6;
  const int fr = lane & 15, row = lane >> 4, pr = lane >> 5, l32 = lane & 31;
  const int gw = w * NWAVES + wid, ngw = nw * NWAVES;
  const float* sb = reinterpret_cast<const float*>(p.U1 + U1_S_OFF);
  float* svl = reinterpret_cast<float*>(smem) + wid * 128;
  int* sil = reinterpret_cast<int*>(smem) + wid * 128 + 64;
  int iA, jA, iB, jB;
  slot_ij(l32, iA, jA);
  const bool validB = (l32 + 32) < 50;
  slot_ij(validB ? (l32 + 32) : 0, iB, jB);
  for (int bt = gw; bt < TT * 4; bt += ngw) {
    const int t = bt >> 2, hp = bt & 3;
    {
      const int h = hp * 2 + (row >> 1), z = row & 1;
      const float* sp = sb + (size_t)t * 2048 + (h * 2 + z) * 128;
      const float4 a = *reinterpret_cast<const float4*>(sp + fr * 4);
      const float4 b = *reinterpret_cast<const float4*>(sp + 64 + fr * 4);
      unsigned k0 = (ordf(a.x) & ~127u) | (unsigned)(127 - (4 * fr + 0));
      unsigned k1 = (ordf(a.y) & ~127u) | (unsigned)(127 - (4 * fr + 1));
      unsigned k2 = (ordf(a.z) & ~127u) | (unsigned)(127 - (4 * fr + 2));
      unsigned k3 = (ordf(a.w) & ~127u) | (unsigned)(127 - (4 * fr + 3));
      unsigned k4 = (ordf(b.x) & ~127u) | (unsigned)(127 - (64 + 4 * fr + 0));
      unsigned k5 = (ordf(b.y) & ~127u) | (unsigned)(127 - (64 + 4 * fr + 1));
      unsigned k6 = (ordf(b.z) & ~127u) | (unsigned)(127 - (64 + 4 * fr + 2));
      unsigned k7 = (ordf(b.w) & ~127u) | (unsigned)(127 - (64 + 4 * fr + 3));
      CSWAP(k0, k1); CSWAP(k2, k3); CSWAP(k4, k5); CSWAP(k6, k7);
      CSWAP(k0, k2); CSWAP(k1, k3); CSWAP(k4, k6); CSWAP(k5, k7);
      CSWAP(k1, k2); CSWAP(k5, k6); CSWAP(k0, k4); CSWAP(k3, k7);
      CSWAP(k1, k5); CSWAP(k2, k6);
      CSWAP(k1, k4); CSWAP(k3, k6);
      CSWAP(k2, k4); CSWAP(k3, k5);
      CSWAP(k3, k4);
      unsigned mine = 0;
#pragma unroll
      for (int it = 0; it < 16; ++it) {
        const unsigned m = row_max_u(k0);
        if (fr == it) mine = m;
        const bool c = (k0 == m);
        k0 = c ? k1 : k0; k1 = c ? k2 : k1; k2 = c ? k3 : k2; k3 = c ? k4 : k3;
        k4 = c ? k5 : k4; k5 = c ? k6 : k5; k6 = c ? k7 : k6; k7 = c ? 0u : k7;
      }
      __builtin_amdgcn_wave_barrier();
      svl[row * 16 + fr] = unordf(mine & ~127u);
      sil[row * 16 + fr] = 127 - (int)(mine & 127u);
      __builtin_amdgcn_wave_barrier();
    }
    {
      const float* v0 = svl + (2 * pr) * 16;
      const float* v1 = svl + (2 * pr + 1) * 16;
      unsigned kA = (ordf(v0[iA] + v1[jA]) & ~63u) | (unsigned)(63 - l32);
      unsigned kB = validB ? ((ordf(v0[iB] + v1[jB]) & ~63u) | (unsigned)(63 - (l32 + 32))) : 0u;
      unsigned mine = 0;
#pragma unroll
      for (int it = 0; it < 16; ++it) {
        unsigned m = row_max_u(umax_(kA, kB));
        m = umax_(m, (unsigned)__shfl_xor((int)m, 16));
        if (l32 == it) mine = m;
        kA = (kA == m) ? 0u : kA;
        kB = (kB == m) ? 0u : kB;
      }
      int ii, jj;
      slot_ij(63 - (int)(mine & 63u), ii, jj);
      ii &= 15; jj &= 15;
      const float cv = v0[ii] + v1[jj];
      const int eidx = sil[(2 * pr) * 16 + ii] * 128 + sil[(2 * pr + 1) * 16 + jj];
      const float mx = row_max_f(cv);
      const float ex = __expf(cv - mx);
      const float sm = row_sum_f(ex);
      if (l32 < 16) {
        const int h = hp * 2 + pr;
        p.pidx[(size_t)t * 128 + h * 16 + l32] = eidx;
        p.pgate[(size_t)t * 128 + h * 16 + l32] = ex / sm;
      }
    }
  }
}

DEVINL void phase_p23(const Params& p, int layer, int w, int nw, char* smem, int gwid) {
  GEMM_LANE_VARS
  const int l64 = tidx(gwid) & 63, wid8 = tidx(gwid) >> 6, half = tidx(gwid) >> 8;
  const int row = l64 >> 4, pr = l64 >> 5, l32 = l64 & 31;
  const bf16_t* qb = reinterpret_cast<const bf16_t*>(p.U1);
  float* tiles = reinterpret_cast<float*>(smem);
  float* svl = reinterpret_cast<float*>(smem + 131072) + wid8 * 128;
  int* sil = reinterpret_cast<int*>(smem + 131072) + wid8 * 128 + 64;
  int iA, jA, iB, jB;
  slot_ij(l32, iA, jA);
  const bool validB = (l32 + 32) < 50;
  slot_ij(validB ? (l32 + 32) : 0, iB, jB);
  for (int unit = w; unit < 96 * 8; unit += nw) {
    const int h = unit / 96, rt = unit % 96;
    const int row0 = rt * 128;
    {
      f32x4 acc[4][4];
      gemm_tile_128(qb + (size_t)row0 * 2048 + (h * 2 + half) * 128, 2048, p.keysb + (size_t)(layer * 2 + half) * 16384, 128, 128, smem + half * 16384, acc, gwid);
      float* tz = tiles + half * 16384;
#pragma unroll
      for (int m = 0; m < 4; ++m)
#pragma unroll
        for (int n = 0; n < 4; ++n)
#pragma unroll
          for (int jj = 0; jj < 4; ++jj) tz[(wr * 64 + m * 16 + fq * 4 + jj) * 128 + wc * 64 + n * 16 + fr] = acc[m][n][jj];
    }
    __syncthreads();
#pragma unroll 1
    for (int i = 0; i < 8; ++i) {
      const int tl = wid8 * 16 + i * 2;
      {
        const int z = row & 1, tt = tl + (row >> 1);
        const float* sp = tiles + z * 16384 + tt * 128;
        const float4 a = *reinterpret_cast<const float4*>(sp + fr * 4);
        const float4 b = *reinterpret_cast<const float4*>(sp + 64 + fr * 4);
        unsigned k0 = (ordf(a.x) & ~127u) | (unsigned)(127 - (4 * fr + 0));
        unsigned k1 = (ordf(a.y) & ~127u) | (unsigned)(127 - (4 * fr + 1));
        unsigned k2 = (ordf(a.z) & ~127u) | (unsigned)(127 - (4 * fr + 2));
        unsigned k3 = (ordf(a.w) & ~127u) | (unsigned)(127 - (4 * fr + 3));
        unsigned k4 = (ordf(b.x) & ~127u) | (unsigned)(127 - (64 + 4 * fr + 0));
        unsigned k5 = (ordf(b.y) & ~127u) | (unsigned)(127 - (64 + 4 * fr + 1));
        unsigned k6 = (ordf(b.z) & ~127u) | (unsigned)(127 - (64 + 4 * fr + 2));
        unsigned k7 = (ordf(b.w) & ~127u) | (unsigned)(127 - (64 + 4 * fr + 3));
        CSWAP(k0, k1); CSWAP(k2, k3); CSWAP(k4, k5); CSWAP(k6, k7);
        CSWAP(k0, k2); CSWAP(k1, k3); CSWAP(k4, k6); CSWAP(k5, k7);
        CSWAP(k1, k2); CSWAP(k5, k6); CSWAP(k0, k4); CSWAP(k3, k7);
        CSWAP(k1, k5); CSWAP(k2, k6);
        CSWAP(k1, k4); CSWAP(k3, k6);
        CSWAP(k2, k4); CSWAP(k3, k5);
        CSWAP(k3, k4);
        unsigned mine = 0;
#pragma unroll
        for (int it = 0; it < 16; ++it) {
          const unsigned m = row_max_u(k0);
          if (fr == it) mine = m;
          const bool c = (k0 == m);
          k0 = c ? k1 : k0; k1 = c ? k2 : k1; k2 = c ? k3 : k2; k3 = c ? k4 : k3;
          k4 = c ? k5 : k4; k5 = c ? k6 : k5; k6 = c ? k7 : k6; k7 = c ? 0u : k7;
        }
        __builtin_amdgcn_wave_barrier();
        svl[row * 16 + fr] = unordf(mine & ~127u);
        sil[row * 16 + fr] = 127 - (int)(mine & 127u);
        __builtin_amdgcn_wave_barrier();
      }
      {
        const float* v0 = svl + (2 * pr) * 16;
        const float* v1 = svl + (2 * pr + 1) * 16;
        unsigned kA = (ordf(v0[iA] + v1[jA]) & ~63u) | (unsigned)(63 - l32);
        unsigned kB = validB ? ((ordf(v0[iB] + v1[jB]) & ~63u) | (unsigned)(63 - (l32 + 32))) : 0u;
        unsigned mine = 0;
#pragma unroll
        for (int it = 0; it < 16; ++it) {
          unsigned m = row_max_u(umax_(kA, kB));
          m = umax_(m, (unsigned)__shfl_xor((int)m, 16));
          if (l32 == it) mine = m;
          kA = (kA == m) ? 0u : kA;
          kB = (kB == m) ? 0u : kB;
        }
        int ii, jj;
        slot_ij(63 - (int)(mine & 63u), ii, jj);
        ii &= 15; jj &= 15;
        const float cv = v0[ii] + v1[jj];
        const int eidx = sil[(2 * pr) * 16 + ii] * 128 + sil[(2 * pr + 1) * 16 + jj];
        const float mx = row_max_f(cv);
        const float ex = __expf(cv - mx);
        const float sm = row_sum_f(ex);
        if (l32 < 16) {
          const int t = row0 + tl + pr;
          p.pidx[(size_t)t * 128 + h * 16 + l32] = eidx;
          p.pgate[(size_t)t * 128 + h * 16 + l32] = ex / sm;
        }
      }
    }
    __syncthreads();
  }
}

DEVINL float gelu_exact(float x) { return 0.5f * x * (1.0f + erff(x * 0.7071067811865476f)); }

typedef __attribute__((ext_vector_type(8))) int i32x8;
#define P4_WAVE_LDS 19456
DEVINL void phase_p4(const Params& p, int layer, int w, int nw, char* smem, int gwid) {
  const int wid = __builtin_amdgcn_readfirstlane(tidx(gwid) >> 6);
  const int gw = w * NWAVES + wid, ngw = nw * NWAVES;
  const unsigned char* U = reinterpret_cast<const unsigned char*>(p.ub) + (size_t)layer * 16384 * 512;
  const unsigned char* V = reinterpret_cast<const unsigned char*>(p.vb) + (size_t)layer * 16384 * 512;
  const unsigned char* Usc = reinterpret_cast<const unsigned char*>(p.ub) + (size_t)65536 * 512 + (size_t)layer * 16384 * 32;
  const unsigned char* Vsc = reinterpret_cast<const unsigned char*>(p.vb) + (size_t)65536 * 512 + (size_t)layer * 16384 * 32;
  const float* lng = p.in[9] + (size_t)(layer * 2 + 1) * 1024;
  const float* lnb = p.in[10] + (size_t)(layer * 2 + 1) * 1024;
  float* xout = (layer == 3) ? p.out : p.xbuf;
  char* wl = smem + wid * P4_WAVE_LDS;
  unsigned char* xq = reinterpret_cast<unsigned char*>(wl);
  unsigned char* xsc = xq + 1536;
  float* wgt = reinterpret_cast<float*>(wl + 2048);
  int* il = reinterpret_cast<int*>(wl + 2560);
  unsigned char* vscl = reinterpret_cast<unsigned char*>(wl) + 3072;
  unsigned char* ring = reinterpret_cast<unsigned char*>(wl) + 7168;
  for (int t = gw; t < TT; t += ngw) {
    __builtin_amdgcn_wave_barrier();
    const int lane = tidx(gwid) & 63, fr = lane & 15, fq = lane >> 4;
    const int gl = lane;
    {
      const uint4 a = *reinterpret_cast<const uint4*>(p.hbuf + (size_t)t * DM + gl * 16);
      const uint4 b = *reinterpret_cast<const uint4*>(p.hbuf + (size_t)t * DM + gl * 16 + 8);
      float x[16];
      x[0] = bflo(a.x); x[1] = bfhi(a.x); x[2] = bflo(a.y); x[3] = bfhi(a.y); x[4] = bflo(a.z); x[5] = bfhi(a.z); x[6] = bflo(a.w); x[7] = bfhi(a.w);
      x[8] = bflo(b.x); x[9] = bfhi(b.x); x[10] = bflo(b.y); x[11] = bfhi(b.y); x[12] = bflo(b.z); x[13] = bfhi(b.z); x[14] = bflo(b.w); x[15] = bfhi(b.w);
#pragma unroll
      for (int term = 0; term < 3; ++term) {
        float mx = 0.f;
#pragma unroll
        for (int q = 0; q < 16; ++q) mx = fmaxf(mx, fabsf(x[q]));
        mx = fmaxf(mx, __int_as_float(__builtin_amdgcn_update_dpp(0, __float_as_int(mx), DPP_QP_1032, 0xf, 0xf, true)));
        const unsigned yb = __float_as_uint(mx * (1.0f / 6.0f));
        unsigned eb = ((yb >> 23) & 0xFFu) + ((yb & 0x7FFFFFu) ? 1u : 0u);
        eb = eb < 1u ? 1u : (eb > 254u ? 254u : eb);
        if (mx == 0.f) eb = 127u;
        const float inv = __uint_as_float((254u - eb) << 23), sc = __uint_as_float(eb << 23);
        unsigned w0 = 0, w1 = 0;
#define Q4(q) w0 = __builtin_amdgcn_cvt_scalef32_pk_fp4_f32(w0, x[2 * q] * inv, x[2 * q + 1] * inv, 1.0f, q); \
               w1 = __builtin_amdgcn_cvt_scalef32_pk_fp4_f32(w1, x[8 + 2 * q] * inv, x[8 + 2 * q + 1] * inv, 1.0f, q);
        Q4(0) Q4(1) Q4(2) Q4(3)
#undef Q4
        uint2 o2; o2.x = w0; o2.y = w1;
        *reinterpret_cast<uint2*>(xq + term * 512 + lane * 8) = o2;
        if ((lane & 1) == 0) { const int bb = lane >> 1; xsc[term * 32 + (bb & 3) * 8 + (bb >> 2)] = (unsigned char)eb; }
        if (term < 2) {
#define R4(q) { const __attribute__((ext_vector_type(2))) float a2 = __builtin_amdgcn_cvt_scalef32_pk_f32_fp4(w0, 1.0f, q); \
                const __attribute__((ext_vector_type(2))) float b2 = __builtin_amdgcn_cvt_scalef32_pk_f32_fp4(w1, 1.0f, q); \
                x[2 * q] -= sc * a2.x; x[2 * q + 1] -= sc * a2.y; x[8 + 2 * q] -= sc * b2.x; x[8 + 2 * q + 1] -= sc * b2.y; }
          R4(0) R4(1) R4(2) R4(3)
#undef R4
        }
      }
      il[lane] = p.pidx[(size_t)t * 128 + gl];
      il[64 + lane] = p.pidx[(size_t)t * 128 + 64 + gl];
    }
    __builtin_amdgcn_wave_barrier();
#pragma unroll
    for (int i = 0; i < 4; ++i) {
      const int rr = il[i * 32 + (lane >> 1)];
      __builtin_amdgcn_global_load_lds((const unsigned*)(Vsc + (size_t)rr * 32 + (lane & 1) * 16), (unsigned*)(vscl + i * 1024 + lane * 16), 16, 0, 0);
    }
    f32x4 acc[8];
#pragma unroll
    for (int g = 0; g < 8; ++g) acc[g] = (f32x4){0.f, 0.f, 0.f, 0.f};
    {
      const int dr = lane >> 3, dpc = (lane & 7) ^ (lane >> 3);
      unsigned sclo[8], schi[8];
      unsigned xslo[3], xshi[3];
#pragma unroll
      for (int term = 0; term < 3; ++term) { const uint2 s2 = *reinterpret_cast<const uint2*>(xsc + term * 32 + fq * 8); xslo[term] = s2.x; xshi[term] = s2.y; }
#pragma unroll
      for (int g = 0; g < 8; ++g) {
        const uint2 s2 = *reinterpret_cast<const uint2*>(Usc + (size_t)il[g * 16 + fr] * 32 + fq * 8);
        sclo[g] = s2.x; schi[g] = s2.y;
      }
      const int rd0 = fr * 128 + ((fq ^ (fr & 7)) * 16), rd1 = fr * 128 + (((4 + fq) ^ (fr & 7)) * 16);
#define P4_ISSUE(tile_c, tile_g, slot) do { \
        const unsigned _o0 = (unsigned)il[(tile_g) * 16 + dr] * 512u + (unsigned)dpc * 16u + (unsigned)((tile_c) * 128); \
        const unsigned _o1 = (unsigned)il[(tile_g) * 16 + 8 + dr] * 512u + (unsigned)dpc * 16u + (unsigned)((tile_c) * 128); \
        __builtin_amdgcn_global_load_lds((const unsigned*)(U + _o0), (unsigned*)(ring + (slot) * 2048 + lane * 16), 16, 0, 0); \
        __builtin_amdgcn_global_load_lds((const unsigned*)(U + _o1), (unsigned*)(ring + (slot) * 2048 + 1024 + lane * 16), 16, 0, 0); } while (0)
#define P4_WAITV(n) asm volatile("s_waitcnt vmcnt(" #n ")" ::: "memory")
      P4_ISSUE(0, 0, 0); P4_ISSUE(0, 1, 1); P4_ISSUE(0, 2, 2); P4_ISSUE(0, 3, 3); P4_ISSUE(0, 4, 4); P4_ISSUE(0, 5, 5);
#pragma unroll 1
      for (int c = 0; c < 4; ++c) {
        i32x8 xb[3][2];
#pragma unroll
        for (int term = 0; term < 3; ++term)
#pragma unroll
          for (int m2 = 0; m2 < 2; ++m2) {
            const uint4 x4 = *reinterpret_cast<const uint4*>(xq + term * 512 + (c * 8 + m2 * 4 + fq) * 16);
            xb[term][m2] = (i32x8){(int)x4.x, (int)x4.y, (int)x4.z, (int)x4.w, 0, 0, 0, 0};
          }
        const int xs0 = (c < 2) ? (int)xslo[0] : (int)xshi[0], xs1 = (c < 2) ? (int)xslo[1] : (int)xshi[1], xs2 = (c < 2) ? (int)xslo[2] : (int)xshi[2];
#pragma unroll
        for (int g = 0; g < 8; ++g) {
          const int ti = c * 8 + g;
          if (c < 3 || g < 3) P4_WAITV(10);
          else if (g == 3) P4_WAITV(8);
          else if (g == 4) P4_WAITV(6);
          else if (g == 5) P4_WAITV(4);
          else if (g == 6) P4_WAITV(2);
          else P4_WAITV(0);
          const int slot = ti % 6;
          const uint4 a0v = *reinterpret_cast<const uint4*>(ring + slot * 2048 + rd0);
          const uint4 a1v = *reinterpret_cast<const uint4*>(ring + slot * 2048 + rd1);
          asm volatile("s_waitcnt lgkmcnt(0)" ::: "memory");
          if (ti + 6 < 32) P4_ISSUE((ti + 6) >> 3, (g + 6) & 7, slot);
          const i32x8 A0 = (i32x8){(int)a0v.x, (int)a0v.y, (int)a0v.z, (int)a0v.w, 0, 0, 0, 0};
          const i32x8 A1 = (i32x8){(int)a1v.x, (int)a1v.y, (int)a1v.z, (int)a1v.w, 0, 0, 0, 0};
          const int sreg = (c < 2) ? (int)sclo[g] : (int)schi[g];
          if ((c & 1) == 0) {
            acc[g] = __builtin_amdgcn_mfma_scale_f32_16x16x128_f8f6f4(A0, xb[0][0], acc[g], 4, 4, 0, sreg, 0, xs0);
            acc[g] = __builtin_amdgcn_mfma_scale_f32_16x16x128_f8f6f4(A1, xb[0][1], acc[g], 4, 4, 1, sreg, 1, xs0);
            acc[g] = __builtin_amdgcn_mfma_scale_f32_16x16x128_f8f6f4(A0, xb[1][0], acc[g], 4, 4, 0, sreg, 0, xs1);
            acc[g] = __builtin_amdgcn_mfma_scale_f32_16x16x128_f8f6f4(A1, xb[1][1], acc[g], 4, 4, 1, sreg, 1, xs1);
            acc[g] = __builtin_amdgcn_mfma_scale_f32_16x16x128_f8f6f4(A0, xb[2][0], acc[g], 4, 4, 0, sreg, 0, xs2);
            acc[g] = __builtin_amdgcn_mfma_scale_f32_16x16x128_f8f6f4(A1, xb[2][1], acc[g], 4, 4, 1, sreg, 1, xs2);
          } else {
            acc[g] = __builtin_amdgcn_mfma_scale_f32_16x16x128_f8f6f4(A0, xb[0][0], acc[g], 4, 4, 2, sreg, 2, xs0);
            acc[g] = __builtin_amdgcn_mfma_scale_f32_16x16x128_f8f6f4(A1, xb[0][1], acc[g], 4, 4, 3, sreg, 3, xs0);
            acc[g] = __builtin_amdgcn_mfma_scale_f32_16x16x128_f8f6f4(A0, xb[1][0], acc[g], 4, 4, 2, sreg, 2, xs1);
            acc[g] = __builtin_amdgcn_mfma_scale_f32_16x16x128_f8f6f4(A1, xb[1][1], acc[g], 4, 4, 3, sreg, 3, xs1);
            acc[g] = __builtin_amdgcn_mfma_scale_f32_16x16x128_f8f6f4(A0, xb[2][0], acc[g], 4, 4, 2, sreg, 2, xs2);
            acc[g] = __builtin_amdgcn_mfma_scale_f32_16x16x128_f8f6f4(A1, xb[2][1], acc[g], 4, 4, 3, sreg, 3, xs2);
          }
          __builtin_amdgcn_sched_barrier(0);
        }
      }
#undef P4_ISSUE
    }
#pragma unroll
    for (int g = 0; g < 8; ++g) {
      const float4 gt = *reinterpret_cast<const float4*>(p.pgate + (size_t)t * 128 + g * 16 + fq * 4);
      float4 wv;
      wv.x = gt.x * gelu_exact(acc[g][0]);
      wv.y = gt.y * gelu_exact(acc[g][1]);
      wv.z = gt.z * gelu_exact(acc[g][2]);
      wv.w = gt.w * gelu_exact(acc[g][3]);
      if (fr == 0) *reinterpret_cast<float4*>(wgt + g * 16 + fq * 4) = wv;
    }
    __builtin_amdgcn_wave_barrier();
    float f[16];
#pragma unroll
    for (int e = 0; e < 16; ++e) f[e] = 0.f;
    {
      const int lane = tidx(gwid) & 63;
#define P4V_ISSUE(pp, slot) do { const int _idx = il[2 * (pp) + (lane >> 5)]; \
        __builtin_amdgcn_global_load_lds((const unsigned*)(V + (size_t)_idx * 512 + (lane & 31) * 16), (unsigned*)(ring + (slot) * 1024 + lane * 16), 16, 0, 0); } while (0)
#define P4V_ROW(ee, slot) do { \
        const uint2 cv = *reinterpret_cast<const uint2*>(ring + (slot) * 1024 + ((ee) & 1) * 512 + lane * 8); \
        const unsigned sb = vscl[(ee) * 32 + (lane >> 1)]; \
        const float ws = wgt[ee] * __uint_as_float(sb << 23); \
        P4V_Q(0) P4V_Q(1) P4V_Q(2) P4V_Q(3) } while (0)
#define P4V_Q(q) { const __attribute__((ext_vector_type(2))) float a2 = __builtin_amdgcn_cvt_scalef32_pk_f32_fp4(cv.x, 1.0f, q); \
          const __attribute__((ext_vector_type(2))) float b2 = __builtin_amdgcn_cvt_scalef32_pk_f32_fp4(cv.y, 1.0f, q); \
          f[2 * q] += ws * a2.x; f[2 * q + 1] += ws * a2.y; f[8 + 2 * q] += ws * b2.x; f[8 + 2 * q + 1] += ws * b2.y; }
#pragma unroll
      for (int k = 0; k < 12; ++k) P4V_ISSUE(k, k);
#pragma unroll 1
      for (int pb = 0; pb < 4; ++pb) {
#pragma unroll
        for (int k = 0; k < 12; ++k) {
          const int pp = pb * 12 + k;
          P4_WAITV(11);
          P4V_ROW(2 * pp, k);
          P4V_ROW(2 * pp + 1, k);
          asm volatile("s_waitcnt lgkmcnt(0)" ::: "memory");
          P4V_ISSUE(pp + 12, k);
        }
      }
#pragma unroll
      for (int k = 0; k < 4; ++k) {
        const int pp = 48 + k;
        P4_WAITV(11);
        P4V_ROW(2 * pp, k);
        P4V_ROW(2 * pp + 1, k);
        asm volatile("s_waitcnt lgkmcnt(0)" ::: "memory");
        P4V_ISSUE(pp + 12, k);
      }
#define P4V_TAIL(pp, slot, n) P4_WAITV(n); P4V_ROW(2 * (pp), slot); P4V_ROW(2 * (pp) + 1, slot);
      P4V_TAIL(52, 4, 11) P4V_TAIL(53, 5, 10) P4V_TAIL(54, 6, 9) P4V_TAIL(55, 7, 8) P4V_TAIL(56, 8, 7) P4V_TAIL(57, 9, 6)
      P4V_TAIL(58, 10, 5) P4V_TAIL(59, 11, 4) P4V_TAIL(60, 0, 3) P4V_TAIL(61, 1, 2) P4V_TAIL(62, 2, 1) P4V_TAIL(63, 3, 0)
#undef P4V_TAIL
#undef P4V_ISSUE
#undef P4V_ROW
#undef P4V_Q
#undef P4_WAITV
    }
    const int gl2 = tidx(gwid) & 63;
    const bool next_attn = (layer == 0 || layer == 2);
    const float* mdn = p.mod + ((size_t)(layer + 1) * 9 + cond_of_row(t)) * 6144;
    const float* md = p.mod + ((size_t)layer * 9 + cond_of_row(t)) * 6144 + 5 * 1024;
    float zz[16];
    float s = 0.f;
#pragma unroll
    for (int q = 0; q < 4; ++q) {
      const int col = gl2 * 16 + q * 4;
      const float4 x0 = *reinterpret_cast<const float4*>(p.xbuf + (size_t)t * DM + col);
      const float4 g0 = *reinterpret_cast<const float4*>(md + col);
      zz[q * 4 + 0] = ALPHA_F * x0.x + g0.x * f[q * 4 + 0];
      zz[q * 4 + 1] = ALPHA_F * x0.y + g0.y * f[q * 4 + 1];
      zz[q * 4 + 2] = ALPHA_F * x0.z + g0.z * f[q * 4 + 2];
      zz[q * 4 + 3] = ALPHA_F * x0.w + g0.w * f[q * 4 + 3];
      s += zz[q * 4] + zz[q * 4 + 1] + zz[q * 4 + 2] + zz[q * 4 + 3];
    }
    const float mean = wave_sum(s) * (1.0f / 1024.0f);
    float sv = 0.f;
#pragma unroll
    for (int e = 0; e < 16; ++e) { float d = zz[e] - mean; sv += d * d; }
    const float rstd = rsqrtf(wave_sum(sv) * (1.0f / 1024.0f) + LN_EPS_F);
#pragma unroll
    for (int q = 0; q < 4; ++q) {
      const int col = gl2 * 16 + q * 4;
      const float4 g0 = *reinterpret_cast<const float4*>(lng + col);
      const float4 b0 = *reinterpret_cast<const float4*>(lnb + col);
      float4 o0;
      o0.x = (zz[q * 4 + 0] - mean) * rstd * g0.x + b0.x;
      o0.y = (zz[q * 4 + 1] - mean) * rstd * g0.y + b0.y;
      o0.z = (zz[q * 4 + 2] - mean) * rstd * g0.z + b0.z;
      o0.w = (zz[q * 4 + 3] - mean) * rstd * g0.w + b0.w;
      *reinterpret_cast<float4*>(xout + (size_t)t * DM + col) = o0;
      if (next_attn) {
        const float4 sh = *reinterpret_cast<const float4*>(mdn + col);
        const float4 sc = *reinterpret_cast<const float4*>(mdn + 1024 + col);
        uint2 hb;
        hb.x = pack2(o0.x * (1.0f + sc.x) + sh.x, o0.y * (1.0f + sc.y) + sh.y);
        hb.y = pack2(o0.z * (1.0f + sc.z) + sh.z, o0.w * (1.0f + sc.w) + sh.w);
        *reinterpret_cast<uint2*>(p.hbuf + (size_t)t * DM + col) = hb;
      }
    }
  }
}

DEVINL void phase_a1(const Params& p, int layer, int w, int nw, int gwid) {
  const int lane = tidx(gwid) & 63;
  const int gw = w * NWAVES + (tidx(gwid) >> 6), ngw = nw * NWAVES;
  for (int row = gw; row < TT; row += ngw) {
    const float* md = p.mod + ((size_t)layer * 9 + cond_of_row(row)) * 6144;
#pragma unroll
    for (int k = 0; k < 4; ++k) {
      const int col = k * 256 + lane * 4;
      const float4 x = *reinterpret_cast<const float4*>(p.xbuf + (size_t)row * DM + col);
      const float4 sh = *reinterpret_cast<const float4*>(md + col);
      const float4 sc = *reinterpret_cast<const float4*>(md + 1024 + col);
      uint2 o;
      o.x = pack2(x.x * (1.0f + sc.x) + sh.x, x.y * (1.0f + sc.y) + sh.y);
      o.y = pack2(x.z * (1.0f + sc.z) + sh.z, x.w * (1.0f + sc.w) + sh.w);
      *reinterpret_cast<uint2*>(p.hbuf + (size_t)row * DM + col) = o;
    }
  }
}

DEVINL void phase_a2(const Params& p, int layer, int w, int nw, char* smem, int gwid) {
  const int j = layer >> 1;
  EpiBf16 E; E.O = reinterpret_cast<bf16_t*>(p.U1); E.ldc = 1536;
  pg8::ASelOne as; as.A = (const char*)p.hbuf;
  pg8::StaticOrder S; S.init(TT, 1536, nw, w);
  pg8::gemm_phase<EpiBf16, pg8::ASelOne>((PG8_LAS unsigned char*)smem, as, p.attn_wqkv_t + (size_t)j * 1536 * 1024, 1024, S, E, gwid);
}

DEVINL void load16(const bf16_t* src, float (&x)[16]) {
  const uint4 a = *reinterpret_cast<const uint4*>(src);
  const uint4 b = *reinterpret_cast<const uint4*>(src + 8);
  x[0] = bflo(a.x); x[1] = bfhi(a.x); x[2] = bflo(a.y); x[3] = bfhi(a.y); x[4] = bflo(a.z); x[5] = bfhi(a.z); x[6] = bflo(a.w); x[7] = bfhi(a.w);
  x[8] = bflo(b.x); x[9] = bfhi(b.x); x[10] = bflo(b.y); x[11] = bfhi(b.y); x[12] = bflo(b.z); x[13] = bfhi(b.z); x[14] = bflo(b.w); x[15] = bfhi(b.w);
}
DEVINL void store16bf(bf16_t* dst, const float (&x)[16]) {
  uint4 a, b;
  a.x = pack2(x[0], x[1]); a.y = pack2(x[2], x[3]); a.z = pack2(x[4], x[5]); a.w = pack2(x[6], x[7]);
  b.x = pack2(x[8], x[9]); b.y = pack2(x[10], x[11]); b.z = pack2(x[12], x[13]); b.w = pack2(x[14], x[15]);
  *reinterpret_cast<uint4*>(dst) = a; *reinterpret_cast<uint4*>(dst + 8) = b;
}
DEVINL void headnorm_rope(float (&x)[16], const float* nwgt, int quarter, bool lat, int t, const float* rope) {
  float ss = 0.f;
#pragma unroll
  for (int e = 0; e < 16; ++e) ss += x[e] * x[e];
  ss += __shfl_xor(ss, 1); ss += __shfl_xor(ss, 2);
  const float rinv = rsqrtf(ss * (1.0f / 64.0f) + RMS_EPS_F);
#pragma unroll
  for (int e = 0; e < 16; ++e) x[e] = x[e] * rinv * nwgt[quarter * 16 + e];
  if (lat) {
    const int pos = (quarter < 2) ? (t >> 6) : (t & 63);
    const bool hi = quarter & 1;
#pragma unroll
    for (int e = 0; e < 16; ++e) {
      const float other = __shfl_xor(x[e], 1);
      const float c = rope[(pos * 16 + e) * 2], s = rope[(pos * 16 + e) * 2 + 1];
      x[e] = hi ? (x[e] * c + other * s) : (x[e] * c - other * s);
    }
  }
}

DEVINL void phase_a2b(const Params& p, int layer, int w, int nw, int gwid) {
  const int j = layer >> 1;
  const int lane = tidx(gwid) & 63;
  const int gw = w * NWAVES + (tidx(gwid) >> 6), ngw = nw * NWAVES;
  const bf16_t* qkv = reinterpret_cast<const bf16_t*>(p.U1);
  bf16_t* qb = reinterpret_cast<bf16_t*>(p.U2);
  const float* qn = p.in[29] + j * 64;
  const float* kn = p.in[30] + j * 64;
  for (int row = gw; row < TT; row += ngw) {
    const bool lat = row >= TCTX;
    const int t = lat ? ((row - TCTX) & 1023) : (row & 255);
    const int b = lat ? ((row - TCTX) >> 10) : (row >> 8);
    const bf16_t* src = qkv + (size_t)row * 1536;
    {
      float x[16];
      load16(src + lane * 16, x);
      headnorm_rope(x, qn, lane & 3, lat, t, p.rope);
#pragma unroll
      for (int e = 0; e < 16; ++e) x[e] *= QSCALE_F;
      store16bf(qb + (size_t)row * DM + lane * 16, x);
    }
    if (lane < 16) {
      const int kvh = lane >> 2, quarter = lane & 3;
      float x[16];
      load16(src + 1024 + lane * 16, x);
      headnorm_rope(x, kn, quarter, false, t, p.rope);
      if (lat) {
        const int pos = (quarter < 2) ? (t >> 6) : (t & 63);
        const bool hi = quarter & 1;
#pragma unroll
        for (int e = 0; e < 16; ++e) {
          const float other = __shfl_xor(x[e], 1);
          const float c = p.rope[(pos * 16 + e) * 2], s = p.rope[(pos * 16 + e) * 2 + 1];
          x[e] = hi ? (x[e] * c + other * s) : (x[e] * c - other * s);
        }
        store16bf(p.Klat + ((size_t)((j * 8 + b) * 4 + kvh) * 1536 + 512 + t) * 64 + quarter * 16, x);
      } else {
        store16bf(p.Kctx + ((size_t)((j * 16 + b) * 4 + kvh) * 256 + t) * 64 + quarter * 16, x);
        float* ko = p.out + OUT_CK + ((size_t)(b * 2 + j) * 256 + t) * 256 + kvh * 64 + quarter * 16;
#pragma unroll
        for (int q4 = 0; q4 < 4; ++q4) reinterpret_cast<float4*>(ko)[q4] = make_float4(x[q4 * 4], x[q4 * 4 + 1], x[q4 * 4 + 2], x[q4 * 4 + 3]);
      }
    } else if (lane < 32) {
      const int l2 = lane - 16;
      const int kvh = l2 >> 2, quarter = l2 & 3;
      float x[16];
      load16(src + 1280 + l2 * 16, x);
      if (lat) {
        bf16_t* vd = p.VlatT + (size_t)((j * 8 + b) * 4 + kvh) * 64 * 1536 + 512 + t;
#pragma unroll
        for (int e = 0; e < 16; ++e) vd[(size_t)(quarter * 16 + e) * 1536] = f2bf(x[e]);
      } else {
        bf16_t* vd = p.VctxT + (size_t)((j * 16 + b) * 4 + kvh) * 64 * 256 + t;
#pragma unroll
        for (int e = 0; e < 16; ++e) vd[(size_t)(quarter * 16 + e) * 256] = f2bf(x[e]);
        float* vo = p.out + OUT_CV + ((size_t)(b * 2 + j) * 256 + t) * 256 + kvh * 64 + quarter * 16;
#pragma unroll
        for (int q4 = 0; q4 < 4; ++q4) reinterpret_cast<float4*>(vo)[q4] = make_float4(x[q4 * 4], x[q4 * 4 + 1], x[q4 * 4 + 2], x[q4 * 4 + 3]);
      }
    }
  }
}

DEVINL void phase_a3(const Params& p, int layer, int w, int nw, char* smem, int gwid) {
  const int j = layer >> 1;
  const int lane = tidx(gwid) & 63, wid = __builtin_amdgcn_readfirstlane(tidx(gwid) >> 6);
  const int ql = lane & 31, hh = lane >> 5;
  const bf16_t* qb = reinterpret_cast<const bf16_t*>(p.U2);
  const int drow = wid * 8 + (lane >> 3);
  const int dsp = (lane & 7) ^ ((lane >> 3) & 7);
  for (int item = w; item < 768; item += nw) {
    int kvh, Tk, row0;
    const bf16_t *Kb, *Vt;
    if (item < 512) {
      const int b = item >> 6, qblk = item & 15;
      kvh = (item >> 4) & 3;
      Kb = p.Klat + (size_t)((j * 8 + b) * 4 + kvh) * 1536 * 64;
      Vt = p.VlatT + (size_t)((j * 8 + b) * 4 + kvh) * 64 * 1536;
      Tk = 1536; row0 = TCTX + b * 1024 + qblk * 64;
    } else {
      const int it = item - 512;
      const int b = it >> 4, qblk = it & 3;
      kvh = (it >> 2) & 3;
      Kb = p.Kctx + (size_t)((j * 16 + b) * 4 + kvh) * 256 * 64;
      Vt = p.VctxT + (size_t)((j * 16 + b) * 4 + kvh) * 64 * 256;
      Tk = 256; row0 = b * 256 + qblk * 64;
    }
    const int hq = kvh * 4 + (wid >> 1);
    const int qrow = row0 + (wid & 1) * 32 + ql;
    bf16x8 bq[4];
#pragma unroll
    for (int ks = 0; ks < 4; ++ks) bq[ks] = *reinterpret_cast<const bf16x8*>(qb + (size_t)qrow * DM + hq * 64 + ks * 16 + hh * 8);
    f32x16 o0, o1;
#pragma unroll
    for (int r = 0; r < 16; ++r) { o0[r] = 0.f; o1[r] = 0.f; }
    float mrun = -1e30f, lrun = 0.f;
    const int ntile = Tk >> 6;
#define A3_DMA(kt_, st_) do { \
      __builtin_amdgcn_global_load_lds((const unsigned*)(Kb + (size_t)((kt_) * 64 + drow) * 64 + dsp * 8), (unsigned*)(smem + (st_) * 16384 + wid * 1024 + lane * 16), 16, 0, 0); \
      __builtin_amdgcn_global_load_lds((const unsigned*)(Vt + (size_t)drow * Tk + (kt_) * 64 + dsp * 8), (unsigned*)(smem + (st_) * 16384 + 8192 + wid * 1024 + lane * 16), 16, 0, 0); } while (0)
    __syncthreads();
    A3_DMA(0, 0);
    for (int kt = 0; kt < ntile; ++kt) {
      asm volatile("s_waitcnt vmcnt(0)" ::: "memory");
      __syncthreads();
      if (kt + 1 < ntile) A3_DMA(kt + 1, (kt + 1) & 1);
      const char* Kt_ = smem + (kt & 1) * 16384;
      const char* Vt_ = Kt_ + 8192;
      f32x16 sacc[2];
#pragma unroll
      for (int kb2 = 0; kb2 < 2; ++kb2) {
#pragma unroll
        for (int r = 0; r < 16; ++r) sacc[kb2][r] = 0.f;
        const int r_ = kb2 * 32 + ql;
#pragma unroll
        for (int ks = 0; ks < 4; ++ks) {
          const bf16x8 ka = *reinterpret_cast<const bf16x8*>(Kt_ + r_ * 128 + (((ks * 2 + hh) ^ (r_ & 7)) * 16));
          sacc[kb2] = __builtin_amdgcn_mfma_f32_32x32x16_bf16(ka, bq[ks], sacc[kb2], 0, 0, 0);
        }
      }
      float tmax = sacc[0][0];
#pragma unroll
      for (int r = 1; r < 16; ++r) tmax = fmaxf(tmax, sacc[0][r]);
#pragma unroll
      for (int r = 0; r < 16; ++r) tmax = fmaxf(tmax, sacc[1][r]);
      tmax = fmaxf(tmax, __shfl_xor(tmax, 32));
      const float mnew = fmaxf(mrun, tmax);
      const float corr = exp2f(mrun - mnew);
      mrun = mnew;
      lrun *= corr;
#pragma unroll
      for (int r = 0; r < 16; ++r) { o0[r] *= corr; o1[r] *= corr; }
#pragma unroll
      for (int kb2 = 0; kb2 < 2; ++kb2) {
        float pv[16];
#pragma unroll
        for (int r = 0; r < 16; ++r) { pv[r] = exp2f(sacc[kb2][r] - mnew); lrun += pv[r]; }
#pragma unroll
        for (int s2 = 0; s2 < 2; ++s2) {
          union { bf16x8 v; unsigned u[4]; } pb;
#pragma unroll
          for (int q = 0; q < 4; ++q) pb.u[q] = pack2(pv[s2 * 8 + q * 2], pv[s2 * 8 + q * 2 + 1]);
          const int P1 = 4 * kb2 + 2 * s2;
#pragma unroll
          for (int dblk = 0; dblk < 2; ++dblk) {
            const int r_ = dblk * 32 + ql;
            const uint2 lo = *reinterpret_cast<const uint2*>(Vt_ + r_ * 128 + ((P1 ^ (r_ & 7)) * 16) + 8 * hh);
            const uint2 hi = *reinterpret_cast<const uint2*>(Vt_ + r_ * 128 + (((P1 + 1) ^ (r_ & 7)) * 16) + 8 * hh);
            union { bf16x8 v; unsigned u[4]; } va;
            va.u[0] = lo.x; va.u[1] = lo.y; va.u[2] = hi.x; va.u[3] = hi.y;
            if (dblk == 0) o0 = __builtin_amdgcn_mfma_f32_32x32x16_bf16(va.v, pb.v, o0, 0, 0, 0);
            else o1 = __builtin_amdgcn_mfma_f32_32x32x16_bf16(va.v, pb.v, o1, 0, 0, 0);
          }
        }
      }
    }
#undef A3_DMA
    const float ltot = lrun + __shfl_xor(lrun, 32);
    const float inv = 1.0f / ltot;
#pragma unroll
    for (int g = 0; g < 4; ++g) {
      uint2 oa, ob;
      oa.x = pack2(o0[4 * g] * inv, o0[4 * g + 1] * inv); oa.y = pack2(o0[4 * g + 2] * inv, o0[4 * g + 3] * inv);
      ob.x = pack2(o1[4 * g] * inv, o1[4 * g + 1] * inv); ob.y = pack2(o1[4 * g + 2] * inv, o1[4 * g + 3] * inv);
      *reinterpret_cast<uint2*>(p.abuf + (size_t)qrow * DM + hq * 64 + 8 * g + 4 * hh) = oa;
      *reinterpret_cast<uint2*>(p.abuf + (size_t)qrow * DM + hq * 64 + 32 + 8 * g + 4 * hh) = ob;
    }
  }
}

#define XB_TMO      128
#define XB_XCNT(j)  (256  + 64 * (j))
#define XB_XSUB(j)  (1280 + 64 * (j))
#define XB_XGEN(j)  (2304 + 64 * (j))
#define XB_TOP      3328
#define XB_TOPGEN   3392
#define XCD_BAR_WORDS 3456
#define XB_SPIN_CAP (1u << 22)
#define LAS __attribute__((address_space(3)))

DEVINL unsigned xb_ld(unsigned* p) { return __hip_atomic_load(p, __ATOMIC_RELAXED, __HIP_MEMORY_SCOPE_AGENT); }
DEVINL unsigned xb_add(unsigned* p, unsigned v) { return __hip_atomic_fetch_add(p, v, __ATOMIC_RELAXED, __HIP_MEMORY_SCOPE_AGENT); }
DEVINL unsigned xb_xcc_id() { return (unsigned)__builtin_amdgcn_s_getreg((3 << 11) | 20) & 0xFu; }
#define XB_SPIN(cond, bar) do { unsigned _sp = 0; while (cond) { __builtin_amdgcn_s_sleep(1); \
    if ((++_sp & 255u) == 0u) { if (xb_ld(&(bar)[XB_TMO])) break; if (_sp > XB_SPIN_CAP) { atomicAdd(&(bar)[XB_TMO], 1u); break; } } } } while (0)

struct XcdBarrier { unsigned* bar; unsigned x; volatile LAS unsigned* st; };

DEVINL XcdBarrier xcd_barrier_post(unsigned* bar, volatile LAS unsigned* st) {
  XcdBarrier b; b.bar = bar; b.x = xb_xcc_id(); b.st = st;
  if (threadIdx.x == 0) (void)xb_add(&bar[XB_XCNT(b.x)], 1u);
  return b;
}
DEVINL void xcd_barrier_complete(unsigned* bar, unsigned x, unsigned& nloc, unsigned& nx) {
  const unsigned G = gridDim.x * gridDim.y * gridDim.z;
  unsigned sum, cnt, mine, sp = 0u;
  for (;;) {
    sum = 0u; cnt = 0u; mine = 0u;
#pragma unroll
    for (unsigned j = 0; j < 16; ++j) { const unsigned c = xb_ld(&bar[XB_XCNT(j)]); sum += c; cnt += (c > 0u) ? 1u : 0u; mine = (j == x) ? c : mine; }
    if (sum == G) break;
    __builtin_amdgcn_s_sleep(1);
    if ((++sp & 255u) == 0u) { if (xb_ld(&bar[XB_TMO])) break; if (sp > XB_SPIN_CAP) { atomicAdd(&bar[XB_TMO], 1u); break; } }
  }
  nloc = mine > 0u ? mine : 1u; nx = cnt > 0u ? cnt : 1u;
}
DEVINL void xcd_barrier(const XcdBarrier& b) {
  asm volatile("s_waitcnt vmcnt(0)" ::: "memory");
  __syncthreads();
  if (threadIdx.x == 0) {
    unsigned* bar = b.bar;
    __builtin_amdgcn_s_waitcnt(0);
    unsigned nloc = b.st[0], nx = b.st[1];
    if (nloc == 0u) { xcd_barrier_complete(bar, b.x, nloc, nx); b.st[0] = nloc; b.st[1] = nx; }
    const unsigned old = xb_add(&bar[XB_XSUB(b.x)], 1u);
    const unsigned gen = old / nloc;
    if (old + 1u == (gen + 1u) * nloc) {
      __builtin_amdgcn_fence(__ATOMIC_RELEASE, "agent");
      asm volatile("s_waitcnt vmcnt(0)" ::: "memory");
      const unsigned og = xb_add(&bar[XB_TOP], 1u);
      const unsigned tg = og / nx;
      if (og + 1u == (tg + 1u) * nx) xb_add(&bar[XB_TOPGEN], 1u);
      else XB_SPIN(xb_ld(&bar[XB_TOPGEN]) == tg, bar);
      __builtin_amdgcn_fence(__ATOMIC_ACQUIRE, "agent");
      xb_add(&bar[XB_XGEN(b.x)], 1u);
      asm volatile("s_waitcnt vmcnt(0)" ::: "memory");
    } else {
      XB_SPIN(xb_ld(&bar[XB_XGEN(b.x)]) == gen, bar);
      __builtin_amdgcn_fence(__ATOMIC_ACQUIRE, "agent");
      asm volatile("s_waitcnt vmcnt(0)" ::: "memory");
    }
  }
  __syncthreads();
}

extern __shared__ __attribute__((aligned(16))) char dyn_smem[];
__global__ void __launch_bounds__(NTHREADS, 2) mega_kernel(Params p) {
  char* smem = dyn_smem;
  cg::grid_group grid = cg::this_grid();
  const int w = blockIdx.x, nw = gridDim.x;
  const int gwid = __builtin_amdgcn_readfirstlane((int)(threadIdx.x >> 6));
  if (p.use_cg_sync) grid.sync();
  volatile LAS unsigned* xst = (volatile LAS unsigned*)(smem + SMEM_BYTES - 16);
  if (threadIdx.x == 0) { xst[0] = 0u; xst[1] = 0u; }
  __syncthreads();
  XcdBarrier xb = xcd_barrier_post(p.bar, xst);
#define GSYNC() xcd_barrier(xb)
#ifndef REP_PREP
#define REP_PREP 1
#endif
#ifndef REP_R4
#define REP_R4 1
#endif
#ifndef REP_P3
#define REP_P3 1
#endif
#ifndef REP_P4L3
#define REP_P4L3 1
#endif
#ifndef REP_A3
#define REP_A3 1
#endif
#ifndef REP_GEMM
#define REP_GEMM 1
#endif
#ifndef REP_SG
#define REP_SG 1
#endif
#ifndef REP_EW
#define REP_EW 1
#endif
  for (int rep = 0; rep < REP_PREP; ++rep) { phase_prep(p, w, nw, smem, gwid); GSYNC(); }
  for (int layer = 0; layer < 4; ++layer) {
    if ((layer & 1) == 0) {
      for (int rep = 0; rep < REP_EW; ++rep) { phase_r1(p, layer, w, nw, gwid); GSYNC(); }
      for (int rep = 0; rep < REP_GEMM; ++rep) { phase_r2(p, layer, w, nw, smem, gwid); GSYNC(); }
      for (int rep = 0; rep < REP_SG; ++rep) { phase_r3(p, layer, w, nw, smem, gwid); GSYNC(); }
      for (int rep = 0; rep < REP_R4; ++rep) { phase_r4(p, layer, w, nw, smem, gwid); GSYNC(); }
      for (int rep = 0; rep < REP_EW; ++rep) { phase_r5(p, layer, w, nw, gwid); GSYNC(); }
    } else {
      for (int rep = 0; rep < REP_GEMM; ++rep) { phase_a2(p, layer, w, nw, smem, gwid); GSYNC(); }
      for (int rep = 0; rep < REP_EW; ++rep) { phase_a2b(p, layer, w, nw, gwid); GSYNC(); }
      for (int rep = 0; rep < REP_A3; ++rep) { phase_a3(p, layer, w, nw, smem, gwid); GSYNC(); }
    }
    for (int rep = 0; rep < REP_GEMM; ++rep) { phase_wo(p, layer, w, nw, smem, gwid); GSYNC(); }
    for (int rep = 0; rep < REP_EW; ++rep) { phase_ln1(p, layer, w, nw, gwid); GSYNC(); }
    for (int rep = 0; rep < REP_GEMM; ++rep) { phase_p1(p, layer, w, nw, smem, gwid); GSYNC(); }
    for (int rep = 0; rep < REP_P3; ++rep) { phase_p23(p, layer, w, nw, smem, gwid); GSYNC(); }
    for (int rep = 0; rep < (layer == 3 ? REP_P4L3 : 1); ++rep) { phase_p4(p, layer, w, nw, smem, gwid); GSYNC(); }
  }
}

static inline char* carve(char*& cur, size_t bytes) {
  char* r = cur;
  cur += (bytes + 255) & ~(size_t)255;
  return r;
}

extern "C" void kernel_launch(void* const* d_in, const int* in_sizes, int n_in, void* d_out, int out_size, void* d_ws,
                              size_t ws_size, hipStream_t stream) {
  Params p;
  memset(&p, 0, sizeof(p));
  for (int i = 0; i < 35; ++i) p.in[i] = (const float*)d_in[i];
  p.out = (float*)d_out;
  char* cur = (char*)d_ws;
  p.bar = (unsigned*)carve(cur, 16384);
  p.mod = (float*)carve(cur, (size_t)4 * 9 * 6144 * 4);
  p.rope = (float*)carve(cur, 64 * 16 * 2 * 4);
  p.rwkv_in_t = (bf16_t*)carve(cur, (size_t)2 * RW_N * 1024 * 2);
  p.w2t = (bf16_t*)carve(cur, (size_t)4 * 65536 * 2);
  p.a2t = (bf16_t*)carve(cur, (size_t)4 * 65536 * 2);
  p.g2t = (bf16_t*)carve(cur, (size_t)2 * 131072 * 2);
  p.rwkv_wo_t = (bf16_t*)carve(cur, (size_t)2 * 1048576 * 2);
  p.attn_wqkv_t = (bf16_t*)carve(cur, (size_t)2 * 1536 * 1024 * 2);
  p.attn_wo_t = (bf16_t*)carve(cur, (size_t)2 * 1048576 * 2);
  p.wq_t = (bf16_t*)carve(cur, (size_t)4 * 2048 * 1024 * 2);
  p.keysb = (bf16_t*)carve(cur, (size_t)4 * 2 * 128 * 128 * 2);
  p.ub = (bf16_t*)carve(cur, (size_t)4 * 16384 * 1024 * 2);
  p.vb = (bf16_t*)carve(cur, (size_t)4 * 16384 * 1024 * 2);
  p.uinv = (float*)carve(cur, (size_t)65536 * 4);
  p.vinv = (float*)carve(cur, (size_t)65536 * 4);
  p.Klat = (bf16_t*)carve(cur, (size_t)2 * 8 * 4 * 1536 * 64 * 2);
  p.VlatT = (bf16_t*)carve(cur, (size_t)2 * 8 * 4 * 1536 * 64 * 2);
  p.Kctx = (bf16_t*)carve(cur, (size_t)2 * 16 * 4 * 256 * 64 * 2);
  p.VctxT = (bf16_t*)carve(cur, (size_t)2 * 16 * 4 * 256 * 64 * 2);
  p.xbuf = (float*)carve(cur, (size_t)TT * DM * 4);
  p.zbuf = (float*)carve(cur, (size_t)TT * DM * 4);
  p.hbuf = (bf16_t*)carve(cur, (size_t)TT * DM * 2);
  p.abuf = (bf16_t*)carve(cur, (size_t)TT * DM * 2);
  p.U1 = carve(cur, (size_t)TT * DM * 14);
  p.U2 = carve(cur, (size_t)TT * DM * 8);
  p.U3 = carve(cur, (size_t)TT * DM * 8);
  p.pidx = (int*)carve(cur, (size_t)TT * 128 * 4);
  p.pgate = (float*)carve(cur, (size_t)TT * 128 * 4);
  for (int f = 0; f < 16; ++f) p.freqs[f] = pow(10000.0, -(double)f / 16.0);
  if ((size_t)(cur - (char*)d_ws) > ws_size) {
    fprintf(stderr, "workspace too small: need %zu have %zu\n", (size_t)(cur - (char*)d_ws), ws_size);
    return;
  }
  static int grid_blocks = 0;
  if (!grid_blocks) {
    int dev = 0, cus = 0, per_cu = 0;
    (void)hipGetDevice(&dev);
    (void)hipDeviceGetAttribute(&cus, hipDeviceAttributeMultiprocessorCount, dev);
    (void)hipFuncSetAttribute((const void*)mega_kernel, hipFuncAttributeMaxDynamicSharedMemorySize, SMEM_BYTES);
    (void)hipOccupancyMaxActiveBlocksPerMultiprocessor(&per_cu, mega_kernel, NTHREADS, SMEM_BYTES);
    if (per_cu > 1) per_cu = 1;
    if (per_cu < 1) per_cu = 1;
    grid_blocks = cus * per_cu;
  }
  (void)hipMemsetAsync(p.bar, 0, 16384, stream);
  void* args[] = {&p};
  hipError_t e = hipLaunchCooperativeKernel((void*)mega_kernel, dim3(grid_blocks), dim3(NTHREADS), args, SMEM_BYTES, stream);
  if (e != hipSuccess) fprintf(stderr, "cooperative launch failed: %s (grid %d)\n", hipGetErrorString(e), grid_blocks);
}
```

Measured before the change: 4.218 ms.

## Split RWKV chunk scan into producer/consumer wave pipeline for long chains

Restructures the RWKV-7 chunked scan phase so that each long (1024-token latent) chain is processed by three cooperating waves. One wave does the DMA and elementwise staging, one does the intra-chunk matrix solve, and one does the state update and output, handing off through triple and double buffered LDS with spin counters. Short context chains still run one per wave in the old serial style. The aim is to shorten the serial critical path of the long chains by overlapping stages, at the cost of spin synchronisation and more LDS. The tidx helper also switches to inline mbcnt asm.

Measured after the change: 4.031 ms. -4.4%, faster.

```diff
diff --git a/kernel.hip b/kernel.hip
--- a/kernel.hip
+++ b/kernel.hip
@@ -73,7 +73,8 @@
 
 DEVINL int lane_id() { return (int)__builtin_amdgcn_mbcnt_hi(~0u, __builtin_amdgcn_mbcnt_lo(~0u, 0u)); }
 DEVINL int tidx(int gwid) {
-  int t = gwid * 64 + lane_id(); asm volatile("" : "+v"(t)); return t;
+  int l; asm volatile("v_mbcnt_lo_u32_b32 %0, -1, 0\n\tv_mbcnt_hi_u32_b32 %0, -1, %0" : "=v"(l));
+  return gwid * 64 + l;
 }
 typedef __bf16 bf16v2_ __attribute__((ext_vector_type(2)));
 typedef float f32v2_ __attribute__((ext_vector_type(2)));
@@ -668,262 +669,361 @@
 }
 
 typedef __attribute__((ext_vector_type(4))) short bf16x4;
-#define R4_WAVE_LDS 36864
-DEVINL unsigned short bfbits(float f) { return f2bf(f); }
 DEVINL bf16x4 pack4(float a, float b, float c, float d) {
   union { bf16x4 v; unsigned u[2]; } r; r.u[0] = pack2(a, b); r.u[1] = pack2(c, d); return r.v;
 }
-DEVINL void phase_r4(const Params& p, int layer, int w, int nw, char* smem, int gwid) {
-  const int j = layer >> 1;
-  const int lane = tidx(gwid) & 63, wid = __builtin_amdgcn_readfirstlane(tidx(gwid) >> 6);
-  const int fr = lane & 15, fq = lane >> 4;
-  if (wid >= 3) return;
+struct R4Chain { int base, Tlen, colb, z, seq, h; };
+DEVINL R4Chain r4_chain(int c) {
+  R4Chain k;
+  if (c < 256) { k.seq = 16 + (c >> 5); k.h = (c >> 1) & 15; k.z = c & 1; }
+  else { const int cc = c - 256; k.seq = cc >> 5; k.h = (cc >> 1) & 15; k.z = cc & 1; }
+  k.Tlen = k.seq < 16 ? 256 : 1024;
+  k.base = k.seq < 16 ? k.seq * 256 : TCTX + (k.seq - 16) * 1024;
+  k.colb = k.h * 64;
+  return k;
+}
+#define R4E_KH 0
+#define R4E_AH 2048
+#define R4E_QH 4096
+#define R4E_RH 6144
+#define R4E_QHT 8192
+#define R4E_ATT 10240
+#define R4E_KTT 12288
+#define R4E_VT 14336
+#define R4E_WC 16384
+#define R4E_BYTES 16640
+#define R4M_QP 0
+#define R4M_AY 2048
+#define R4M_Z 3072
+#define R4M_BYTES 5120
+#define R4S_BYTES 2560
+#define R4RAW_BYTES 14336
+
+DEVINL void r4_dma(const Params& p, const R4Chain& k, int t0, char* rawb, int lane) {
   const bf16_t* rb = reinterpret_cast<const bf16_t*>(p.U2);
   const bf16_t* kb = rb + (size_t)TT * DM;
   const bf16_t* vb = kb + (size_t)TT * DM;
   const bf16_t* kkb = vb + (size_t)TT * DM;
   const float* wdec = reinterpret_cast<const float*>(p.U1);
   const bf16_t* aa = reinterpret_cast<const bf16_t*>(p.U1 + U1_AA_OFF);
-  float* yout = reinterpret_cast<float*>(p.U3);
-  char* wl = smem + wid * R4_WAVE_LDS;
-  bf16_t* khR = reinterpret_cast<bf16_t*>(wl);
-  bf16_t* ahR = khR + 1024;
-  bf16_t* qhR = ahR + 1024;
-  bf16_t* rhR = qhR + 1024;
-  bf16_t* qhT = rhR + 1024;
-  bf16_t* AtT = qhT + 1024;
-  bf16_t* KtT = AtT + 1024;
-  bf16_t* vT = KtT + 1024;
-  float* NfT = reinterpret_cast<float*>(vT + 1024);
-  float* WCf = NfT + 256;
-  bf16_t* TTl = reinterpret_cast<bf16_t*>(WCf + 64);
-  bf16_t* AkqR = TTl + 256;
-  bf16_t* GR = AkqR + 256;
-  bf16_t* QpR = khR;
-  char* rawb = wl + 20480;
+#pragma unroll
+  for (int i_ = 0; i_ < 2; ++i_) {
+    const int t_ = t0 + 8 * i_ + (lane >> 3);
+    const int row_ = k.base + (k.z == 0 ? t_ : (k.Tlen - 1 - t_));
+    const size_t o_ = (size_t)row_ * DM + k.colb + (lane & 7) * 8;
+    __builtin_amdgcn_global_load_lds((const unsigned*)(rb + o_), (unsigned*)(rawb + i_ * 1024 + lane * 16), 16, 0, 0);
+    __builtin_amdgcn_global_load_lds((const unsigned*)(kb + o_), (unsigned*)(rawb + 2048 + i_ * 1024 + lane * 16), 16, 0, 0);
+    __builtin_amdgcn_global_load_lds((const unsigned*)(kkb + o_), (unsigned*)(rawb + 4096 + i_ * 1024 + lane * 16), 16, 0, 0);
+    __builtin_amdgcn_global_load_lds((const unsigned*)(aa + (size_t)k.z * TT * DM + o_), (unsigned*)(rawb + 6144 + i_ * 1024 + lane * 16), 16, 0, 0);
+    __builtin_amdgcn_global_load_lds((const unsigned*)(vb + o_), (unsigned*)(rawb + 8192 + i_ * 1024 + lane * 16), 16, 0, 0);
+  }
+#pragma unroll
+  for (int i_ = 0; i_ < 4; ++i_) {
+    const int t_ = t0 + 4 * i_ + (lane >> 4);
+    const int row_ = k.base + (k.z == 0 ? t_ : (k.Tlen - 1 - t_));
+    __builtin_amdgcn_global_load_lds((const unsigned*)(wdec + ((size_t)k.z * TT + row_) * DM + k.colb + (lane & 15) * 4), (unsigned*)(rawb + 10240 + i_ * 1024 + lane * 16), 16, 0, 0);
+  }
+}
+
+DEVINL void r4_stageE(const char* rawb, char* eb, float kal, int lane) {
   const bf16_t* rawR = reinterpret_cast<const bf16_t*>(rawb);
   const bf16_t* rawK = rawR + 1024;
   const bf16_t* rawKK = rawK + 1024;
   const bf16_t* rawA = rawKK + 1024;
   const bf16_t* rawV = rawA + 1024;
   const float* rawW = reinterpret_cast<const float*>(rawb + 10240);
+  bf16_t* khR = reinterpret_cast<bf16_t*>(eb + R4E_KH);
+  bf16_t* ahR = reinterpret_cast<bf16_t*>(eb + R4E_AH);
+  bf16_t* qhR = reinterpret_cast<bf16_t*>(eb + R4E_QH);
+  bf16_t* rhR = reinterpret_cast<bf16_t*>(eb + R4E_RH);
+  bf16_t* qhT = reinterpret_cast<bf16_t*>(eb + R4E_QHT);
+  bf16_t* AtT = reinterpret_cast<bf16_t*>(eb + R4E_ATT);
+  bf16_t* KtT = reinterpret_cast<bf16_t*>(eb + R4E_KTT);
+  bf16_t* vT = reinterpret_cast<bf16_t*>(eb + R4E_VT);
+  float* WCf = reinterpret_cast<float*>(eb + R4E_WC);
+  float wx[16];
+#pragma unroll
+  for (int t = 0; t < 16; ++t) wx[t] = rawW[t * 64 + lane];
+  float WCl = 1.0f;
+#pragma unroll
+  for (int t = 0; t < 16; ++t) WCl *= wx[t];
+  WCf[lane] = WCl;
+  float Wc = 1.0f;
+#pragma unroll
+  for (int th = 0; th < 2; ++th) {
+    float at8[8], kt8[8], qh8[8];
+    unsigned vb8[8];
+#pragma unroll
+    for (int u = 0; u < 8; ++u) {
+      const int t = th * 8 + u;
+      const float rr = bf2f(rawR[t * 64 + lane]), kx = bf2f(rawK[t * 64 + lane]), kkx = bf2f(rawKK[t * 64 + lane]);
+      const float ax = bf2f(rawA[t * 64 + lane]);
+      vb8[u] = rawV[t * 64 + lane];
+      const float kd = kx * (1.0f + (ax - 1.0f) * kal);
+      const float kka = kkx * ax;
+      const float qh = Wc * kkx;
+      Wc *= wx[t];
+      const float rh = Wc * rr;
+      const float iw = __builtin_amdgcn_rcpf(Wc);
+      const float kh = kd * iw, ah = kka * iw;
+      khR[t * 64 + lane] = f2bf(kh); ahR[t * 64 + lane] = f2bf(ah);
+      qhR[t * 64 + lane] = f2bf(qh); rhR[t * 64 + lane] = f2bf(rh);
+      at8[u] = ah * WCl; kt8[u] = kh * WCl; qh8[u] = qh;
+    }
+    uint4 o;
+    o.x = pack2(at8[0], at8[1]); o.y = pack2(at8[2], at8[3]); o.z = pack2(at8[4], at8[5]); o.w = pack2(at8[6], at8[7]);
+    *reinterpret_cast<uint4*>(AtT + lane * 16 + th * 8) = o;
+    o.x = pack2(kt8[0], kt8[1]); o.y = pack2(kt8[2], kt8[3]); o.z = pack2(kt8[4], kt8[5]); o.w = pack2(kt8[6], kt8[7]);
+    *reinterpret_cast<uint4*>(KtT + lane * 16 + th * 8) = o;
+    o.x = pack2(qh8[0], qh8[1]); o.y = pack2(qh8[2], qh8[3]); o.z = pack2(qh8[4], qh8[5]); o.w = pack2(qh8[6], qh8[7]);
+    *reinterpret_cast<uint4*>(qhT + lane * 16 + th * 8) = o;
+    o.x = vb8[0] | (vb8[1] << 16); o.y = vb8[2] | (vb8[3] << 16); o.z = vb8[4] | (vb8[5] << 16); o.w = vb8[6] | (vb8[7] << 16);
+    *reinterpret_cast<uint4*>(vT + lane * 16 + th * 8) = o;
+  }
+}
+
+DEVINL void r4_stageM(const char* eb, char* mb, char* sc, int lane) {
+  const int fr = lane & 15, fq = lane >> 4;
+  const bf16_t* khR = reinterpret_cast<const bf16_t*>(eb + R4E_KH);
+  const bf16_t* ahR = reinterpret_cast<const bf16_t*>(eb + R4E_AH);
+  const bf16_t* qhR = reinterpret_cast<const bf16_t*>(eb + R4E_QH);
+  const bf16_t* rhR = reinterpret_cast<const bf16_t*>(eb + R4E_RH);
+  const bf16_t* qhT = reinterpret_cast<const bf16_t*>(eb + R4E_QHT);
+  const bf16_t* AtT = reinterpret_cast<const bf16_t*>(eb + R4E_ATT);
+  const bf16_t* KtT = reinterpret_cast<const bf16_t*>(eb + R4E_KTT);
+  bf16_t* QpR = reinterpret_cast<bf16_t*>(mb + R4M_QP);
+  float* NfT = reinterpret_cast<float*>(sc);
+  bf16_t* TTl = reinterpret_cast<bf16_t*>(sc + 1024);
+  bf16_t* AkqR = reinterpret_cast<bf16_t*>(sc + 1536);
+  bf16_t* GR = reinterpret_cast<bf16_t*>(sc + 2048);
+  f32x4 Akq = {0.f, 0.f, 0.f, 0.f}, Aaq = Akq, Akr = Akq, Aar = Akq;
+#pragma unroll
+  for (int ks = 0; ks < 2; ++ks) {
+    const bf16x8 khA = *reinterpret_cast<const bf16x8*>(khR + fr * 64 + ks * 32 + fq * 8);
+    const bf16x8 ahA = *reinterpret_cast<const bf16x8*>(ahR + fr * 64 + ks * 32 + fq * 8);
+    const bf16x8 qhB = *reinterpret_cast<const bf16x8*>(qhR + fr * 64 + ks * 32 + fq * 8);
+    const bf16x8 rhB = *reinterpret_cast<const bf16x8*>(rhR + fr * 64 + ks * 32 + fq * 8);
+    Akq = __builtin_amdgcn_mfma_f32_16x16x32_bf16(khA, qhB, Akq, 0, 0, 0);
+    Aaq = __builtin_amdgcn_mfma_f32_16x16x32_bf16(ahA, qhB, Aaq, 0, 0, 0);
+    Akr = __builtin_amdgcn_mfma_f32_16x16x32_bf16(khA, rhB, Akr, 0, 0, 0);
+    Aar = __builtin_amdgcn_mfma_f32_16x16x32_bf16(ahA, rhB, Aar, 0, 0, 0);
+  }
+#pragma unroll
+  for (int e = 0; e < 4; ++e) {
+    const int s = 4 * fq + e;
+    if (!(s < fr)) { Akq[e] = 0.f; Aaq[e] = 0.f; }
+    if (!(s <= fr)) { Akr[e] = 0.f; Aar[e] = 0.f; }
+  }
+  __builtin_amdgcn_wave_barrier();
+  *reinterpret_cast<f32x4*>(NfT + fr * 16 + 4 * fq) = Aaq;
+#pragma unroll
+  for (int e = 0; e < 4; ++e) AkqR[(4 * fq + e) * 16 + fr] = f2bf(Akq[e]);
+  __builtin_amdgcn_wave_barrier();
   {
-    const int c = w + nw * wid;
-    if (c >= 768) return;
-    int seq, h, z;
-    if (c < 256) { seq = 16 + (c >> 5); h = (c >> 1) & 15; z = c & 1; }
-    else { int cc = c - 256; seq = cc >> 5; h = (cc >> 1) & 15; z = cc & 1; }
-    const int Tlen = seq < 16 ? 256 : 1024;
-    const int base = seq < 16 ? seq * 256 : TCTX + (seq - 16) * 1024;
-    const int colb = h * 64;
-    const float kal = p.in[23][j * 1024 + colb + lane];
-    f32x4 ST[4][4];
-    if (seq >= 16) {
-      const float* s0 = p.in[3] + ((((size_t)(seq - 16) * 2 + j) * 2 + z) * 16 + h) * 4096;
-#pragma unroll
-      for (int b = 0; b < 4; ++b)
-#pragma unroll
-        for (int nb = 0; nb < 4; ++nb) ST[b][nb] = *reinterpret_cast<const f32x4*>(s0 + (size_t)(16 * nb + fr) * 64 + 16 * b + 4 * fq);
-    } else {
-#pragma unroll
-      for (int b = 0; b < 4; ++b)
-#pragma unroll
-        for (int nb = 0; nb < 4; ++nb) ST[b][nb] = (f32x4){0.f, 0.f, 0.f, 0.f};
-    }
-#define R4_DMA(t0_) do { \
-      _Pragma("unroll") for (int i_ = 0; i_ < 2; ++i_) { \
-        const int t_ = (t0_) + 8 * i_ + (lane >> 3); \
-        const int row_ = base + (z == 0 ? t_ : (Tlen - 1 - t_)); \
-        const size_t o_ = (size_t)row_ * DM + colb + (lane & 7) * 8; \
-        __builtin_amdgcn_global_load_lds((const unsigned*)(rb + o_), (unsigned*)(rawb + i_ * 1024 + lane * 16), 16, 0, 0); \
-        __builtin_amdgcn_global_load_lds((const unsigned*)(kb + o_), (unsigned*)(rawb + 2048 + i_ * 1024 + lane * 16), 16, 0, 0); \
-        __builtin_amdgcn_global_load_lds((const unsigned*)(kkb + o_), (unsigned*)(rawb + 4096 + i_ * 1024 + lane * 16), 16, 0, 0); \
-        __builtin_amdgcn_global_load_lds((const unsigned*)(aa + (size_t)z * TT * DM + o_), (unsigned*)(rawb + 6144 + i_ * 1024 + lane * 16), 16, 0, 0); \
-        __builtin_amdgcn_global_load_lds((const unsigned*)(vb + o_), (unsigned*)(rawb + 8192 + i_ * 1024 + lane * 16), 16, 0, 0); \
-      } \
-      _Pragma("unroll") for (int i_ = 0; i_ < 4; ++i_) { \
-        const int t_ = (t0_) + 4 * i_ + (lane >> 4); \
-        const int row_ = base + (z == 0 ? t_ : (Tlen - 1 - t_)); \
-        __builtin_amdgcn_global_load_lds((const unsigned*)(wdec + ((size_t)z * TT + row_) * DM + colb + (lane & 15) * 4), (unsigned*)(rawb + 10240 + i_ * 1024 + lane * 16), 16, 0, 0); \
-      } } while (0)
-    R4_DMA(0);
+    float Tr[16];
+#pragma unroll
+    for (int t = 0; t < 16; ++t) {
+      float acc = (fr == t) ? 1.0f : 0.0f;
+#pragma unroll
+      for (int x = 0; x < t; ++x) acc -= Tr[x] * NfT[t * 16 + x];
+      Tr[t] = acc;
+    }
+    if (fq == 0) {
+#pragma unroll
+      for (int t = 0; t < 16; ++t) TTl[t * 16 + fr] = f2bf(Tr[t]);
+    }
+  }
+  __builtin_amdgcn_wave_barrier();
+  const bf16x4 Tb = *reinterpret_cast<const bf16x4*>(TTl + fr * 16 + fq * 4);
+  f32x4 G;
+  {
+    const bf16x4 AkqA = *reinterpret_cast<const bf16x4*>(AkqR + fr * 16 + fq * 4);
+    G = __builtin_amdgcn_mfma_f32_16x16x16bf16_1k(AkqA, Tb, (f32x4){0.f, 0.f, 0.f, 0.f}, 0, 0, 0);
+#pragma unroll
+    for (int b = 0; b < 4; ++b) {
+      const bf16x4 qa = *reinterpret_cast<const bf16x4*>(qhT + (16 * b + fr) * 16 + fq * 4);
+      const f32x4 qp = __builtin_amdgcn_mfma_f32_16x16x16bf16_1k(qa, Tb, (f32x4){0.f, 0.f, 0.f, 0.f}, 0, 0, 0);
+      *reinterpret_cast<bf16x4*>(QpR + fr * 64 + 16 * b + 4 * fq) = pack4(qp[0], qp[1], qp[2], qp[3]);
+    }
+#pragma unroll
+    for (int e = 0; e < 4; ++e) GR[(4 * fq + e) * 16 + fr] = f2bf(G[e]);
+  }
+  __builtin_amdgcn_wave_barrier();
+  {
+    const bf16x4 GA = *reinterpret_cast<const bf16x4*>(GR + fr * 16 + fq * 4);
+    const bf16x4 AarB = pack4(Aar[0], Aar[1], Aar[2], Aar[3]);
+    const f32x4 hm = __builtin_amdgcn_mfma_f32_16x16x16bf16_1k(GA, AarB, (f32x4){0.f, 0.f, 0.f, 0.f}, 0, 0, 0);
+    const f32x4 H = Akr - hm;
+    union { bf16x8 v; bf16x4 h[2]; } ay;
+    ay.h[0] = AarB; ay.h[1] = pack4(H[0], H[1], H[2], H[3]);
+    *reinterpret_cast<bf16x8*>(mb + R4M_AY + lane * 16) = ay.v;
+#pragma unroll
+    for (int b = 0; b < 4; ++b) {
+      const bf16x4 AtB = *reinterpret_cast<const bf16x4*>(AtT + (16 * b + fr) * 16 + fq * 4);
+      const f32x4 zm = __builtin_amdgcn_mfma_f32_16x16x16bf16_1k(GA, AtB, (f32x4){0.f, 0.f, 0.f, 0.f}, 0, 0, 0);
+      const bf16x4 ktv = *reinterpret_cast<const bf16x4*>(KtT + (16 * b + fr) * 16 + fq * 4);
+      union { bf16x4 v; unsigned short s[4]; } ku; ku.v = ktv;
+      *reinterpret_cast<bf16x4*>(mb + R4M_Z + b * 512 + lane * 8) = pack4(bf2f(ku.s[0]) - zm[0], bf2f(ku.s[1]) - zm[1], bf2f(ku.s[2]) - zm[2], bf2f(ku.s[3]) - zm[3]);
+    }
+  }
+}
+
+DEVINL void r4_stageC(const Params& p, const R4Chain& k, int t0, const char* eb, const char* mb, f32x4 (&ST)[4][4], int lane) {
+  const int fr = lane & 15, fq = lane >> 4;
+  const bf16_t* rhR = reinterpret_cast<const bf16_t*>(eb + R4E_RH);
+  const bf16_t* AtT = reinterpret_cast<const bf16_t*>(eb + R4E_ATT);
+  const bf16_t* vT = reinterpret_cast<const bf16_t*>(eb + R4E_VT);
+  const float* WCf = reinterpret_cast<const float*>(eb + R4E_WC);
+  const bf16_t* QpR = reinterpret_cast<const bf16_t*>(mb + R4M_QP);
+  float* yout = reinterpret_cast<float*>(p.U3);
+  bf16x8 QpA[2], rhA[2], AY, AS[4];
+#pragma unroll
+  for (int ks = 0; ks < 2; ++ks) {
+    union { bf16x8 v; bf16x4 h[2]; } u1, u2;
+    u1.h[0] = *reinterpret_cast<const bf16x4*>(QpR + fr * 64 + 32 * ks + 4 * fq);
+    u1.h[1] = *reinterpret_cast<const bf16x4*>(QpR + fr * 64 + 32 * ks + 16 + 4 * fq);
+    u2.h[0] = *reinterpret_cast<const bf16x4*>(rhR + fr * 64 + 32 * ks + 4 * fq);
+    u2.h[1] = *reinterpret_cast<const bf16x4*>(rhR + fr * 64 + 32 * ks + 16 + 4 * fq);
+    QpA[ks] = u1.v; rhA[ks] = u2.v;
+  }
+  AY = *reinterpret_cast<const bf16x8*>(mb + R4M_AY + lane * 16);
+#pragma unroll
+  for (int b = 0; b < 4; ++b) {
+    union { bf16x8 v; bf16x4 h[2]; } u;
+    u.h[0] = *reinterpret_cast<const bf16x4*>(AtT + (16 * b + fr) * 16 + fq * 4);
+    u.h[1] = *reinterpret_cast<const bf16x4*>(mb + R4M_Z + b * 512 + lane * 8);
+    AS[b] = u.v;
+  }
+#pragma unroll
+  for (int nb = 0; nb < 4; ++nb) {
+    bf16x8 Bhi[2];
+#pragma unroll
+    for (int ks = 0; ks < 2; ++ks) {
+      union { bf16x8 v; unsigned u[4]; } hi;
+      hi.u[0] = pack2(ST[2 * ks][nb][0], ST[2 * ks][nb][1]); hi.u[1] = pack2(ST[2 * ks][nb][2], ST[2 * ks][nb][3]);
+      hi.u[2] = pack2(ST[2 * ks + 1][nb][0], ST[2 * ks + 1][nb][1]); hi.u[3] = pack2(ST[2 * ks + 1][nb][2], ST[2 * ks + 1][nb][3]);
+      Bhi[ks] = hi.v;
+    }
+    f32x4 P = {0.f, 0.f, 0.f, 0.f}, R = {0.f, 0.f, 0.f, 0.f};
+    P = __builtin_amdgcn_mfma_f32_16x16x32_bf16(QpA[0], Bhi[0], P, 0, 0, 0);
+    P = __builtin_amdgcn_mfma_f32_16x16x32_bf16(QpA[1], Bhi[1], P, 0, 0, 0);
+    R = __builtin_amdgcn_mfma_f32_16x16x32_bf16(rhA[0], Bhi[0], R, 0, 0, 0);
+    R = __builtin_amdgcn_mfma_f32_16x16x32_bf16(rhA[1], Bhi[1], R, 0, 0, 0);
+    bf16x8 X;
+    {
+      union { bf16x8 v; bf16x4 h[2]; } u;
+      u.h[0] = pack4(-P[0], -P[1], -P[2], -P[3]);
+      u.h[1] = *reinterpret_cast<const bf16x4*>(vT + (16 * nb + fr) * 16 + fq * 4);
+      X = u.v;
+    }
+    const f32x4 Y = __builtin_amdgcn_mfma_f32_16x16x32_bf16(AY, X, R, 0, 0, 0);
+#pragma unroll
+    for (int e = 0; e < 4; ++e) {
+      const int t = t0 + 4 * fq + e;
+      const int row = k.base + (k.z == 0 ? t : (k.Tlen - 1 - t));
+      yout[((size_t)k.z * TT + row) * DM + k.colb + 16 * nb + fr] = Y[e];
+    }
+#pragma unroll
+    for (int b = 0; b < 4; ++b) {
+      const f32x4 wcv = *reinterpret_cast<const f32x4*>(WCf + 16 * b + 4 * fq);
+      ST[b][nb] = __builtin_amdgcn_mfma_f32_16x16x32_bf16(AS[b], X, ST[b][nb] * wcv, 0, 0, 0);
+    }
+    __builtin_amdgcn_sched_barrier(0);
+  }
+}
+
+DEVINL void r4_load_state(const Params& p, const R4Chain& k, int j, f32x4 (&ST)[4][4], int lane) {
+  const int fr = lane & 15, fq = lane >> 4;
+  if (k.seq >= 16) {
+    const float* s0 = p.in[3] + ((((size_t)(k.seq - 16) * 2 + j) * 2 + k.z) * 16 + k.h) * 4096;
+#pragma unroll
+    for (int b = 0; b < 4; ++b)
+#pragma unroll
+      for (int nb = 0; nb < 4; ++nb) ST[b][nb] = *reinterpret_cast<const f32x4*>(s0 + (size_t)(16 * nb + fr) * 64 + 16 * b + 4 * fq);
+  } else {
+#pragma unroll
+    for (int b = 0; b < 4; ++b)
+#pragma unroll
+      for (int nb = 0; nb < 4; ++nb) ST[b][nb] = (f32x4){0.f, 0.f, 0.f, 0.f};
+  }
+}
+DEVINL int r4_ldcnt(volatile int* c) { return *c; }
+#define R4_SPIN(cond) do { while (!(cond)) __builtin_amdgcn_s_sleep(1); } while (0)
+
+DEVINL void phase_r4(const Params& p, int layer, int w, int nw, char* smem, int gwid) {
+  const int j = layer >> 1;
+  const int wid = __builtin_amdgcn_readfirstlane(tidx(gwid) >> 6);
+  char* ebuf = smem;
+  char* mbuf = smem + 3 * R4E_BYTES;
+  char* msc = mbuf + 2 * R4M_BYTES;
+  char* raw0 = msc + R4S_BYTES;
+  volatile int* cnt = reinterpret_cast<volatile int*>(raw0 + R4RAW_BYTES);
+  char* solo = raw0 + R4RAW_BYTES + 64;
+#define R4_SOLO_BYTES (R4E_BYTES + R4M_BYTES + R4S_BYTES + R4RAW_BYTES)
+  if (tidx(gwid) < 3) cnt[tidx(gwid)] = 0;
+  __syncthreads();
+  if (wid == 0) {
+    const int lane = tidx(gwid) & 63;
+    const R4Chain k = r4_chain(w);
+    const float kal = p.in[23][j * 1024 + k.colb + lane];
+    r4_dma(p, k, 0, raw0, lane);
 #pragma unroll 1
-    for (int t0 = 0; t0 < Tlen; t0 += 16) {
+    for (int i = 0; i < 64; ++i) {
+      R4_SPIN(r4_ldcnt(cnt + 2) >= i - 2);
       asm volatile("s_waitcnt vmcnt(0)" ::: "memory");
       __builtin_amdgcn_wave_barrier();
-      {
-        float wx[16];
-#pragma unroll
-        for (int t = 0; t < 16; ++t) wx[t] = rawW[t * 64 + lane];
-        float WCl = 1.0f;
-#pragma unroll
-        for (int t = 0; t < 16; ++t) WCl *= wx[t];
-        WCf[lane] = WCl;
-        float Wc = 1.0f;
-#pragma unroll
-        for (int tp = 0; tp < 8; ++tp) {
-          float at2[2], kt2[2], qh2[2];
-          unsigned vb2[2];
-#pragma unroll
-          for (int u = 0; u < 2; ++u) {
-            const int t = tp * 2 + u;
-            const float rr = bf2f(rawR[t * 64 + lane]), kx = bf2f(rawK[t * 64 + lane]), kkx = bf2f(rawKK[t * 64 + lane]);
-            const float ax = bf2f(rawA[t * 64 + lane]);
-            vb2[u] = rawV[t * 64 + lane];
-            const float kd = kx * (1.0f + (ax - 1.0f) * kal);
-            const float kka = kkx * ax;
-            const float qh = Wc * kkx;
-            Wc *= wx[t];
-            const float rh = Wc * rr;
-            const float iw = __builtin_amdgcn_rcpf(Wc);
-            const float kh = kd * iw, ah = kka * iw;
-            khR[t * 64 + lane] = f2bf(kh); ahR[t * 64 + lane] = f2bf(ah);
-            qhR[t * 64 + lane] = f2bf(qh); rhR[t * 64 + lane] = f2bf(rh);
-            at2[u] = ah * WCl; kt2[u] = kh * WCl; qh2[u] = qh;
-          }
-          *reinterpret_cast<unsigned*>(AtT + lane * 16 + tp * 2) = pack2(at2[0], at2[1]);
-          *reinterpret_cast<unsigned*>(KtT + lane * 16 + tp * 2) = pack2(kt2[0], kt2[1]);
-          *reinterpret_cast<unsigned*>(qhT + lane * 16 + tp * 2) = pack2(qh2[0], qh2[1]);
-          *reinterpret_cast<unsigned*>(vT + lane * 16 + tp * 2) = vb2[0] | (vb2[1] << 16);
-        }
-      }
+      r4_stageE(raw0, ebuf + (i % 3) * R4E_BYTES, kal, lane);
       asm volatile("s_waitcnt lgkmcnt(0)" ::: "memory");
-      if (t0 + 16 < Tlen) R4_DMA(t0 + 16);
+      if (i + 1 < 64) r4_dma(p, k, (i + 1) * 16, raw0, lane);
+      if (lane == 0) cnt[0] = i + 1;
+    }
+  } else if (wid == 1) {
+    const int lane = tidx(gwid) & 63;
+#pragma unroll 1
+    for (int i = 0; i < 64; ++i) {
+      R4_SPIN(r4_ldcnt(cnt + 0) >= i + 1 && r4_ldcnt(cnt + 2) >= i - 1);
       __builtin_amdgcn_wave_barrier();
-      f32x4 Akq = {0.f, 0.f, 0.f, 0.f}, Aaq = Akq, Akr = Akq, Aar = Akq;
-      {
-#pragma unroll
-        for (int ks = 0; ks < 2; ++ks) {
-          const bf16x8 khA = *reinterpret_cast<const bf16x8*>(khR + fr * 64 + ks * 32 + fq * 8);
-          const bf16x8 ahA = *reinterpret_cast<const bf16x8*>(ahR + fr * 64 + ks * 32 + fq * 8);
-          const bf16x8 qhB = *reinterpret_cast<const bf16x8*>(qhR + fr * 64 + ks * 32 + fq * 8);
-          const bf16x8 rhB = *reinterpret_cast<const bf16x8*>(rhR + fr * 64 + ks * 32 + fq * 8);
-          Akq = __builtin_amdgcn_mfma_f32_16x16x32_bf16(khA, qhB, Akq, 0, 0, 0);
-          Aaq = __builtin_amdgcn_mfma_f32_16x16x32_bf16(ahA, qhB, Aaq, 0, 0, 0);
-          Akr = __builtin_amdgcn_mfma_f32_16x16x32_bf16(khA, rhB, Akr, 0, 0, 0);
-          Aar = __builtin_amdgcn_mfma_f32_16x16x32_bf16(ahA, rhB, Aar, 0, 0, 0);
-        }
-#pragma unroll
-        for (int e = 0; e < 4; ++e) {
-          const int s = 4 * fq + e;
-          if (!(s < fr)) { Akq[e] = 0.f; Aaq[e] = 0.f; }
-          if (!(s <= fr)) { Akr[e] = 0.f; Aar[e] = 0.f; }
-        }
-      }
+      r4_stageM(ebuf + (i % 3) * R4E_BYTES, mbuf + (i & 1) * R4M_BYTES, msc, lane);
+      asm volatile("s_waitcnt lgkmcnt(0)" ::: "memory");
+      if (lane == 0) cnt[1] = i + 1;
+    }
+  } else if (wid == 2) {
+    const int lane = tidx(gwid) & 63;
+    const R4Chain k = r4_chain(w);
+    f32x4 ST[4][4];
+    r4_load_state(p, k, j, ST, lane);
+#pragma unroll 1
+    for (int i = 0; i < 64; ++i) {
+      R4_SPIN(r4_ldcnt(cnt + 1) >= i + 1);
       __builtin_amdgcn_wave_barrier();
-      *reinterpret_cast<f32x4*>(NfT + fr * 16 + 4 * fq) = Aaq;
-#pragma unroll
-      for (int e = 0; e < 4; ++e) AkqR[(4 * fq + e) * 16 + fr] = f2bf(Akq[e]);
+      r4_stageC(p, k, i * 16, ebuf + (i % 3) * R4E_BYTES, mbuf + (i & 1) * R4M_BYTES, ST, lane);
+      asm volatile("s_waitcnt lgkmcnt(0)" ::: "memory");
+      if (lane == 0) cnt[2] = i + 1;
+    }
+  } else if (wid < 5) {
+    const int lane = tidx(gwid) & 63;
+    const R4Chain k = r4_chain(w + nw * (wid - 2));
+    char* my = solo + (wid - 3) * R4_SOLO_BYTES;
+    char* eb = my; char* mb = my + R4E_BYTES; char* sc = mb + R4M_BYTES; char* rawb = sc + R4S_BYTES;
+    const float kal = p.in[23][j * 1024 + k.colb + lane];
+    f32x4 ST[4][4];
+    r4_load_state(p, k, j, ST, lane);
+    r4_dma(p, k, 0, rawb, lane);
+#pragma unroll 1
+    for (int t0 = 0; t0 < k.Tlen; t0 += 16) {
+      asm volatile("s_waitcnt vmcnt(0)" ::: "memory");
       __builtin_amdgcn_wave_barrier();
-      {
-        float Tr[16];
-#pragma unroll
-        for (int t = 0; t < 16; ++t) {
-          float acc = (fr == t) ? 1.0f : 0.0f;
-#pragma unroll
-          for (int x = 0; x < t; ++x) acc -= Tr[x] * NfT[t * 16 + x];
-          Tr[t] = acc;
-        }
-        if (fq == 0) {
-#pragma unroll
-          for (int t = 0; t < 16; ++t) TTl[t * 16 + fr] = f2bf(Tr[t]);
-        }
-      }
+      r4_stageE(rawb, eb, kal, lane);
+      asm volatile("s_waitcnt lgkmcnt(0)" ::: "memory");
+      if (t0 + 16 < k.Tlen) r4_dma(p, k, t0 + 16, rawb, lane);
       __builtin_amdgcn_wave_barrier();
-      const bf16x4 Tb = *reinterpret_cast<const bf16x4*>(TTl + fr * 16 + fq * 4);
-      f32x4 G;
-      {
-        const bf16x4 AkqA = *reinterpret_cast<const bf16x4*>(AkqR + fr * 16 + fq * 4);
-        G = __builtin_amdgcn_mfma_f32_16x16x16bf16_1k(AkqA, Tb, (f32x4){0.f, 0.f, 0.f, 0.f}, 0, 0, 0);
-#pragma unroll
-        for (int b = 0; b < 4; ++b) {
-          const bf16x4 qa = *reinterpret_cast<const bf16x4*>(qhT + (16 * b + fr) * 16 + fq * 4);
-          const f32x4 qp = __builtin_amdgcn_mfma_f32_16x16x16bf16_1k(qa, Tb, (f32x4){0.f, 0.f, 0.f, 0.f}, 0, 0, 0);
-          *reinterpret_cast<bf16x4*>(QpR + fr * 64 + 16 * b + 4 * fq) = pack4(qp[0], qp[1], qp[2], qp[3]);
-        }
-#pragma unroll
-        for (int e = 0; e < 4; ++e) GR[(4 * fq + e) * 16 + fr] = f2bf(G[e]);
-      }
+      r4_stageM(eb, mb, sc, lane);
       __builtin_amdgcn_wave_barrier();
-      f32x4 H, Zb[4];
-      {
-        const bf16x4 GA = *reinterpret_cast<const bf16x4*>(GR + fr * 16 + fq * 4);
-        const bf16x4 AarB = pack4(Aar[0], Aar[1], Aar[2], Aar[3]);
-        const f32x4 hm = __builtin_amdgcn_mfma_f32_16x16x16bf16_1k(GA, AarB, (f32x4){0.f, 0.f, 0.f, 0.f}, 0, 0, 0);
-        H = Akr - hm;
-#pragma unroll
-        for (int b = 0; b < 4; ++b) {
-          const bf16x4 AtB = *reinterpret_cast<const bf16x4*>(AtT + (16 * b + fr) * 16 + fq * 4);
-          const f32x4 zm = __builtin_amdgcn_mfma_f32_16x16x16bf16_1k(GA, AtB, (f32x4){0.f, 0.f, 0.f, 0.f}, 0, 0, 0);
-          const bf16x4 ktv = *reinterpret_cast<const bf16x4*>(KtT + (16 * b + fr) * 16 + fq * 4);
-          union { bf16x4 v; unsigned short s[4]; } ku; ku.v = ktv;
-          Zb[b][0] = bf2f(ku.s[0]) - zm[0]; Zb[b][1] = bf2f(ku.s[1]) - zm[1]; Zb[b][2] = bf2f(ku.s[2]) - zm[2]; Zb[b][3] = bf2f(ku.s[3]) - zm[3];
-        }
-      }
-      bf16x8 QpA[2], rhA[2], AY, AS[4];
-      {
-#pragma unroll
-        for (int ks = 0; ks < 2; ++ks) {
-          union { bf16x8 v; bf16x4 h[2]; } u1, u2;
-          u1.h[0] = *reinterpret_cast<const bf16x4*>(QpR + fr * 64 + 32 * ks + 4 * fq);
-          u1.h[1] = *reinterpret_cast<const bf16x4*>(QpR + fr * 64 + 32 * ks + 16 + 4 * fq);
-          u2.h[0] = *reinterpret_cast<const bf16x4*>(rhR + fr * 64 + 32 * ks + 4 * fq);
-          u2.h[1] = *reinterpret_cast<const bf16x4*>(rhR + fr * 64 + 32 * ks + 16 + 4 * fq);
-          QpA[ks] = u1.v; rhA[ks] = u2.v;
-        }
-        {
-          union { bf16x8 v; bf16x4 h[2]; } u;
-          u.h[0] = pack4(Aar[0], Aar[1], Aar[2], Aar[3]); u.h[1] = pack4(H[0], H[1], H[2], H[3]);
-          AY = u.v;
-        }
-#pragma unroll
-        for (int b = 0; b < 4; ++b) {
-          union { bf16x8 v; bf16x4 h[2]; } u;
-          u.h[0] = *reinterpret_cast<const bf16x4*>(AtT + (16 * b + fr) * 16 + fq * 4);
-          u.h[1] = pack4(Zb[b][0], Zb[b][1], Zb[b][2], Zb[b][3]);
-          AS[b] = u.v;
-        }
-      }
-#pragma unroll
-      for (int nb = 0; nb < 4; ++nb) {
-        bf16x8 Bhi[2];
-#pragma unroll
-        for (int ks = 0; ks < 2; ++ks) {
-          union { bf16x8 v; unsigned u[4]; } hi;
-          hi.u[0] = pack2(ST[2 * ks][nb][0], ST[2 * ks][nb][1]); hi.u[1] = pack2(ST[2 * ks][nb][2], ST[2 * ks][nb][3]);
-          hi.u[2] = pack2(ST[2 * ks + 1][nb][0], ST[2 * ks + 1][nb][1]); hi.u[3] = pack2(ST[2 * ks + 1][nb][2], ST[2 * ks + 1][nb][3]);
-          Bhi[ks] = hi.v;
-        }
-        f32x4 P = {0.f, 0.f, 0.f, 0.f}, R = {0.f, 0.f, 0.f, 0.f};
-        P = __builtin_amdgcn_mfma_f32_16x16x32_bf16(QpA[0], Bhi[0], P, 0, 0, 0);
-        P = __builtin_amdgcn_mfma_f32_16x16x32_bf16(QpA[1], Bhi[1], P, 0, 0, 0);
-        R = __builtin_amdgcn_mfma_f32_16x16x32_bf16(rhA[0], Bhi[0], R, 0, 0, 0);
-        R = __builtin_amdgcn_mfma_f32_16x16x32_bf16(rhA[1], Bhi[1], R, 0, 0, 0);
-        bf16x8 X;
-        {
-          union { bf16x8 v; bf16x4 h[2]; } u;
-          u.h[0] = pack4(-P[0], -P[1], -P[2], -P[3]);
-          u.h[1] = *reinterpret_cast<const bf16x4*>(vT + (16 * nb + fr) * 16 + fq * 4);
-          X = u.v;
-        }
-        const f32x4 Y = __builtin_amdgcn_mfma_f32_16x16x32_bf16(AY, X, R, 0, 0, 0);
-#pragma unroll
-        for (int e = 0; e < 4; ++e) {
-          const int t = t0 + 4 * fq + e;
-          const int row = base + (z == 0 ? t : (Tlen - 1 - t));
-          yout[((size_t)z * TT + row) * DM + colb + 16 * nb + fr] = Y[e];
-        }
-#pragma unroll
-        for (int b = 0; b < 4; ++b) {
-          const f32x4 wcv = *reinterpret_cast<const f32x4*>(WCf + 16 * b + 4 * fq);
-          ST[b][nb] = __builtin_amdgcn_mfma_f32_16x16x32_bf16(AS[b], X, ST[b][nb] * wcv, 0, 0, 0);
-        }
-        __builtin_amdgcn_sched_barrier(0);
-      }
-    }
-    if (seq < 16) {
+      r4_stageC(p, k, t0, eb, mb, ST, lane);
+    }
+    {
       const int l2 = tidx(gwid) & 63, fr2 = l2 & 15, fq2 = l2 >> 4;
-      float* so = p.out + OUT_STATE + ((((size_t)seq * 2 + j) * 2 + z) * 16 + h) * 4096;
+      float* so = p.out + OUT_STATE + ((((size_t)k.seq * 2 + j) * 2 + k.z) * 16 + k.h) * 4096;
 #pragma unroll
       for (int b = 0; b < 4; ++b)
 #pragma unroll
```
